# Kernel optimization log

Hardware: AMD Instinct MI355X
Metric: run time of the kernel (lower is better)

The kernel has to match this reference:

```python
"""Hybrid autoregressive decoder trunk of DEPTH layers.
Each layer: RMSNorm -> one combined input projection whose columns are split between
  (a) Mamba-2 SSD head group (z gate, x/B/C with depthwise causal conv, dt; chunked SSD scan; gated RMSNorm)
  (b) multi-scale causal pooling head group (4 channel groups, trailing means over 2/4/8/16 positions minus the token,
      per-group linear map, per-channel scale)
-> concatenation over head groups -> one output projection -> residual add;
RMSNorm -> gated MLP with a width-3 causal depthwise conv between up-projection and activation -> residual add;
per-layer input embedding p[i] projected to D_MODEL, times a sigmoid gate from the normalised residual -> residual add.
Final RMSNorm.
Inputs: x (BATCH, SEQ, D_MODEL), p (DEPTH, BATCH, SEQ, D_PLE), per-layer parameters stacked on a leading DEPTH axis.
Output: (BATCH, SEQ, D_MODEL).
"""
import math
import jax, jax.numpy as jnp
from jax import lax

D_MODEL = 1024
BATCH = 2
SEQ = 16384
DEPTH = 4

D_PLE = 256
SSD_WIDTH = 512
SSD_HEAD_DIM = 64
SSD_HEADS = SSD_WIDTH // SSD_HEAD_DIM
SSD_GROUPS = 2
SSD_STATE = 128
SSD_CONV = 4
SSD_CHUNK = 128
SSD_XBC = SSD_WIDTH + 2 * SSD_GROUPS * SSD_STATE
POOL_WINDOWS = (2, 4, 8, 16)
POOL_WIDTH = D_MODEL - SSD_WIDTH
POOL_GROUP = POOL_WIDTH // len(POOL_WINDOWS)
D_MIX = SSD_WIDTH + POOL_WIDTH
D_IN_PROJ = SSD_WIDTH + SSD_XBC + SSD_HEADS + POOL_WIDTH
D_FF = 2816
FFN_CONV = 3
EPS = 1e-6


def rmsnorm(x, g):
    xf = x.astype(jnp.float32)
    y = xf * lax.rsqrt(jnp.mean(xf * xf, axis=-1, keepdims=True) + EPS)
    return (y * g.astype(jnp.float32)).astype(x.dtype)


def causal_dwconv(x, w, b):
    k_taps = w.shape[0]
    s = x.shape[1]
    xp = jnp.pad(x, ((0, 0), (k_taps - 1, 0), (0, 0)))
    out = b + xp[:, 0:s] * w[0]
    for k in range(1, k_taps):
        out = out + xp[:, k:k + s] * w[k]
    return out


def segsum_exp(a):
    q = a.shape[-1]
    cs = jnp.cumsum(a, axis=-1)
    diff = cs[..., :, None] - cs[..., None, :]
    mask = jnp.tril(jnp.ones((q, q), dtype=bool))
    return jnp.exp(jnp.where(mask, diff, -jnp.inf))


def ssd_scan(x, dt, A, B, C):
    b, l, h, p = x.shape
    g, n = B.shape[-2:]
    e = h // g
    q = SSD_CHUNK
    c = l // q
    X = (x * dt[..., None]).reshape(b, c, q, g, e, p)
    a = (dt * A).reshape(b, c, q, g, e).transpose(0, 3, 4, 1, 2)
    Bc = B.reshape(b, c, q, g, n)
    Cc = C.reshape(b, c, q, g, n)
    a_cs = jnp.cumsum(a, axis=-1)
    CB = jnp.einsum('bclgn,bcsgn->bgcls', Cc, Bc)
    M = CB[:, :, None] * segsum_exp(a)
    y_diag = jnp.einsum('bgecls,bcsgep->bclgep', M, X)
    decay_states = jnp.exp(a_cs[..., -1:] - a_cs).transpose(0, 3, 4, 1, 2)
    states = jnp.einsum('bclgn,bclgep->bcgepn', Bc, X * decay_states[..., None])
    chunk_decay = jnp.exp(a_cs[..., -1])

    def step(s, inp):
        dec, st = inp
        return s * dec[..., None, None] + st, s

    init = jnp.zeros((b, g, e, p, n), jnp.float32)
    _, prev = lax.scan(step, init, (jnp.moveaxis(chunk_decay, -1, 0), jnp.moveaxis(states, 1, 0)))
    y_off = jnp.einsum('bclgn,cbgepn->bclgep', Cc, prev) * jnp.exp(a_cs).transpose(0, 3, 4, 1, 2)[..., None]
    return (y_diag + y_off).reshape(b, l, h, p)


def ssd_branch(z, xbc, dt_raw, conv_w, conv_b, dt_bias, a_log, d_skip, norm_g):
    b, s, _ = z.shape
    f32 = jnp.float32
    xbc = jax.nn.silu(causal_dwconv(xbc, conv_w, conv_b))
    xs, Bm, Cm = jnp.split(xbc, [SSD_WIDTH, SSD_WIDTH + SSD_GROUPS * SSD_STATE], axis=-1)
    dt = jax.nn.softplus(dt_raw.astype(f32) + dt_bias.astype(f32))
    A = -jnp.exp(a_log.astype(f32))
    xh = xs.astype(f32).reshape(b, s, SSD_HEADS, SSD_HEAD_DIM)
    y = ssd_scan(xh, dt, A,
                 Bm.astype(f32).reshape(b, s, SSD_GROUPS, SSD_STATE),
                 Cm.astype(f32).reshape(b, s, SSD_GROUPS, SSD_STATE))
    y = y + xh * d_skip.astype(f32)[:, None]
    y = y.reshape(b, s, SSD_WIDTH) * jax.nn.silu(z.astype(f32))
    gs = SSD_WIDTH // SSD_GROUPS
    y = rmsnorm(y.reshape(b, s, SSD_GROUPS, gs), norm_g.reshape(SSD_GROUPS, gs))
    return y.reshape(b, s, SSD_WIDTH).astype(z.dtype)


def pool_branch(u, pool_w, pool_scale):
    b, s, _ = u.shape
    f32 = jnp.float32
    uf = u.astype(f32).reshape(b, s, len(POOL_WINDOWS), POOL_GROUP)
    cs = jnp.cumsum(uf, axis=1)
    pos = jnp.arange(1, s + 1, dtype=f32)
    outs = []
    for gi, w in enumerate(POOL_WINDOWS):
        c = cs[:, :, gi]
        lag = jnp.pad(c, ((0, 0), (w, 0), (0, 0)))[:, :s]
        mean = (c - lag) / jnp.minimum(pos, float(w))[:, None]
        outs.append(mean - uf[:, :, gi])
    pooled = jnp.stack(outs, axis=2)
    mixed = jnp.einsum('bsgc,gcd->bsgd', pooled, pool_w.astype(f32))
    return (mixed.reshape(b, s, POOL_WIDTH) * pool_scale.astype(f32)).astype(u.dtype)


def conv_ffn(h, w_up, conv_w, conv_b, w_down):
    up = causal_dwconv(h @ w_up, conv_w, conv_b)
    gate, val = jnp.split(up, 2, axis=-1)
    return (jax.nn.gelu(gate) * val) @ w_down


def setup_inputs(seed: int = 0) -> dict:
    key = jax.random.key(seed)
    ks = jax.random.split(key, 24)
    f32 = jnp.float32
    L = DEPTH

    def nrm(k, shape, scale):
        return jax.random.normal(k, shape, f32) * scale

    def gain(k, shape):
        return 1.0 + 0.02 * jax.random.normal(k, shape, f32)

    dt0 = jnp.exp(jax.random.uniform(ks[5], (L, SSD_HEADS), f32, math.log(1e-3), math.log(1e-1)))
    return {
        'x': jax.random.normal(ks[0], (BATCH, SEQ, D_MODEL), f32),
        'p': jax.random.normal(ks[1], (DEPTH, BATCH, SEQ, D_PLE), f32),
        'mix_norm_g': gain(ks[2], (L, D_MODEL)),
        'w_in': nrm(ks[3], (L, D_MODEL, D_IN_PROJ), D_MODEL ** -0.5),
        'ssd_conv_w': nrm(ks[4], (L, SSD_CONV, SSD_XBC), SSD_CONV ** -0.5),
        'ssd_conv_b': nrm(ks[6], (L, SSD_XBC), 0.02),
        'ssd_dt_bias': dt0 + jnp.log(-jnp.expm1(-dt0)),
        'ssd_a_log': jnp.log(jax.random.uniform(ks[7], (L, SSD_HEADS), f32, 1.0, 16.0)),
        'ssd_d': gain(ks[8], (L, SSD_HEADS)),
        'ssd_norm_g': gain(ks[9], (L, SSD_WIDTH)),
        'pool_w': nrm(ks[10], (L, len(POOL_WINDOWS), POOL_GROUP, POOL_GROUP), POOL_GROUP ** -0.5),
        'pool_scale': gain(ks[11], (L, POOL_WIDTH)),
        'w_out': nrm(ks[12], (L, D_MIX, D_MODEL), D_MIX ** -0.5),
        'ffn_norm_g': gain(ks[13], (L, D_MODEL)),
        'ffn_w_up': nrm(ks[14], (L, D_MODEL, 2 * D_FF), D_MODEL ** -0.5),
        'ffn_conv_w': nrm(ks[15], (L, FFN_CONV, 2 * D_FF), FFN_CONV ** -0.5),
        'ffn_conv_b': nrm(ks[16], (L, 2 * D_FF), 0.02),
        'ffn_w_down': nrm(ks[17], (L, D_FF, D_MODEL), D_FF ** -0.5),
        'ple_norm_g': gain(ks[18], (L, D_MODEL)),
        'ple_w_gate': nrm(ks[19], (L, D_MODEL, D_MODEL), D_MODEL ** -0.5),
        'ple_w_proj': nrm(ks[20], (L, D_PLE, D_MODEL), D_PLE ** -0.5),
        'final_norm_g': gain(ks[21], (D_MODEL,)),
    }


def reference(x, p, mix_norm_g, w_in, ssd_conv_w, ssd_conv_b, ssd_dt_bias, ssd_a_log, ssd_d, ssd_norm_g,
              pool_w, pool_scale, w_out, ffn_norm_g, ffn_w_up, ffn_conv_w, ffn_conv_b, ffn_w_down,
              ple_norm_g, ple_w_gate, ple_w_proj, final_norm_g):
    h = x
    splits = [SSD_WIDTH, SSD_WIDTH + SSD_XBC, SSD_WIDTH + SSD_XBC + SSD_HEADS]
    for i in range(DEPTH):
        proj = rmsnorm(h, mix_norm_g[i]) @ w_in[i]
        z, xbc, dt_raw, u = jnp.split(proj, splits, axis=-1)
        y_ssd = ssd_branch(z, xbc, dt_raw, ssd_conv_w[i], ssd_conv_b[i], ssd_dt_bias[i],
                           ssd_a_log[i], ssd_d[i], ssd_norm_g[i])
        y_pool = pool_branch(u, pool_w[i], pool_scale[i])
        h = h + jnp.concatenate([y_ssd, y_pool], axis=-1) @ w_out[i]
        h = h + conv_ffn(rmsnorm(h, ffn_norm_g[i]), ffn_w_up[i], ffn_conv_w[i], ffn_conv_b[i], ffn_w_down[i])
        h = h + (p[i] @ ple_w_proj[i]) * jax.nn.sigmoid(rmsnorm(h, ple_norm_g[i]) @ ple_w_gate[i])
    return rmsnorm(h, final_norm_g)
```

## Files before the change

### kernel.hip

```cpp
#include <hip/hip_runtime.h>
#include <hip/hip_cooperative_groups.h>
#include <cstdio>
#include <cstdint>
namespace cg = cooperative_groups;
namespace pg8 {
#define PG8_LAS __attribute__((address_space(3)))
typedef unsigned short bf16_t;
typedef short bf16x8 __attribute__((ext_vector_type(8)));
typedef float f32x4 __attribute__((ext_vector_type(4)));
typedef unsigned u32x4 __attribute__((ext_vector_type(4)));
constexpr int BM = 256, BK = 64, HALF = 128, HTB = HALF * BK * 2  , STAGE_BYTES = 8 * HTB, NXCD = 8, WGM = 8;

__host__ __device__ __forceinline__ int lds_byte(int r, int c) { const int st = (r >> 4) * 2 + (c >> 5), rr = r & 15, cc = c & 31, ob = rr * 64 + cc * 2; return st * 1024 + (ob ^ (((ob >> 9) & 1) << 5)); }
__host__ __device__ __forceinline__ void stage_rc(int b, int& R, int& C) { const int st = b / 1024, sb = b % 1024, swz = sb ^ (((sb >> 9) & 1) << 5); R = (st >> 1) * 16 + swz / 64; C = (st & 1) * 32 + (swz % 64) / 2; }
__host__ __device__ __forceinline__ int perm32(int rho) { const int n = rho >> 4, i = rho & 15; return 8 * (i >> 2) + 4 * n + (i & 3); }

struct Unit { int pm, pn; };
struct Gemm { const bf16_t* A; const bf16_t* Bt; int M, N, K; };

struct StaticOrder {
    int nM, nN, nwg, G, c;
    __host__ __device__ void init(int M, int N, int G_, int c_) { nM = M / BM; nN = N / BM; nwg = nM * nN; G = G_; c = c_; }
    __host__ __device__ bool next(int i, Unit& u) const {
        const long L = (long)i * G + c; if (L >= nwg) return false;
        int wgid = (int)L; { const int q = nwg / NXCD, r = nwg % NXCD, xcd = wgid % NXCD, off = wgid / NXCD; wgid = (xcd < r ? xcd * (q + 1) : r * (q + 1) + (xcd - r) * q) + off; }
        const int nig = WGM * nN, gid = wgid / nig, fm = gid * WGM, gsz = (nM - fm) < WGM ? (nM - fm) : WGM;
        u.pm = fm + ((wgid % nig) % gsz); u.pn = (wgid % nig) / gsz; return true;
    }
    __device__ __forceinline__ void a_ready(const Unit&) const {}
    __device__ __forceinline__ void done(const Unit&) const {}
};
__device__ __forceinline__ unsigned cvt_pk_bf16(float lo, float hi) { unsigned r; asm volatile("v_cvt_pk_bf16_f32 %0, %1, %2" : "=v"(r) : "v"(lo), "v"(hi)); return r; }

template <class Epi, class Sched, bool ALIGN_EPI = false, bool SP2 = false>
__device__ __forceinline__ void gemm_phase(PG8_LAS unsigned char* lds, const Gemm g, const Sched& S, const Epi& E) {
    int tid_ = threadIdx.x; asm volatile("" : "+v"(tid_));
    const int tid = tid_, wid = __builtin_amdgcn_readfirstlane(tid >> 6), lane = tid & 63, wr = wid >> 2, wc = wid & 3, fr = lane & 15, fq = lane >> 4;
    int K_ = g.K; asm volatile("" : "+s"(K_));
    const int K = K_, nt = K / BK;
    unsigned voffA[2], voffB[2];
#pragma unroll
    for (int i = 0; i < 2; ++i) { int R, C; stage_rc(tid * 16 + i * 8192, R, C); const int Rb = Epi::PERM ? ((R & ~31) + perm32(R & 31)) : R;
        voffA[i] = (unsigned)(R * K + C) * 2u; voffB[i] = (unsigned)(Rb * K + C) * 2u; }
    const size_t kstep = (size_t)(BK * 2);
    const size_t hstep = (size_t)HALF * K * 2;
    const size_t tstep = 2 * hstep;
    const unsigned ldsw = (unsigned)wid * 1024u;
    const int aoff = lds_byte(wr * 64 + fr, fq * 8), boff = lds_byte(wc * 32 + fr, fq * 8);
#define PG8_SA(b, h) (((b) * 2 + (h)) * HTB)
#define PG8_SB(b, h) ((4 + (b) * 2 + (h)) * HTB)
#define PG8_STAGE(bufoff, gbase, voff) do { _Pragma("unroll") for (int _i = 0; _i < 2; ++_i) \
        __builtin_amdgcn_global_load_lds((const unsigned*)((const char*)(gbase) + (voff)[_i]), (PG8_LAS unsigned*)(lds + (bufoff) + ldsw + _i * 8192), 16, 0, 0); } while (0)
#define PG8_LDA(dst, b, h) do { _Pragma("unroll") for (int m = 0; m < 4; ++m) _Pragma("unroll") for (int k = 0; k < 2; ++k) dst[m][k] = *(const PG8_LAS bf16x8*)(lds + PG8_SA(b, h) + aoff + m * 2048 + k * 1024); } while (0)
#define PG8_LDB(dst, b, h) do { _Pragma("unroll") for (int n = 0; n < 2; ++n) _Pragma("unroll") for (int k = 0; k < 2; ++k) dst[n][k] = *(const PG8_LAS bf16x8*)(lds + PG8_SB(b, h) + boff + n * 2048 + k * 1024); } while (0)
#define PG8_MMA(ai, bj, At, Bt) do { __builtin_amdgcn_s_setprio(1); _Pragma("unroll") for (int m = 0; m < 4; ++m) _Pragma("unroll") for (int n = 0; n < 2; ++n) _Pragma("unroll") for (int k = 0; k < 2; ++k) \
        acc[ai][bj][m][n] = __builtin_amdgcn_mfma_f32_16x16x32_bf16(Bt[n][k], At[m][k], acc[ai][bj][m][n], 0, 0, 0); __builtin_amdgcn_s_setprio(0); } while (0)
#define PG8_WAIT_V(n) asm volatile("s_waitcnt vmcnt(" #n ")" ::: "memory")
#define PG8_WAIT_L(n) asm volatile("s_waitcnt lgkmcnt(" #n ")" ::: "memory")
#define PG8_BAR __builtin_amdgcn_s_barrier()
#define PG8_SCHED __builtin_amdgcn_sched_barrier(0)
    Unit cur, nxt; int ui = 0;
    if (!S.next(0, cur)) return;
    f32x4 acc[2][2][4][2];
#pragma unroll
    for (int a = 0; a < 2; ++a)
#pragma unroll
        for (int b = 0; b < 2; ++b)
#pragma unroll
            for (int m = 0; m < 4; ++m)
#pragma unroll
                for (int n = 0; n < 2; ++n) acc[a][b][m][n] = (f32x4){0.f, 0.f, 0.f, 0.f};
    bf16x8 At[4][2], B0[2][2], B1[2][2];
    const char* cA = (const char*)g.A + (size_t)cur.pm * tstep; const char* cB = (const char*)g.Bt + (size_t)cur.pn * tstep;
    S.a_ready(cur);
    if constexpr (SP2) {
        PG8_STAGE(PG8_SB(0, 0), cB, voffB); PG8_STAGE(PG8_SB(0, 1), cB + hstep, voffB); PG8_STAGE(PG8_SA(0, 0), cA, voffA); PG8_STAGE(PG8_SA(0, 1), cA + hstep, voffA);
        if (wr == 1) PG8_BAR;
        PG8_WAIT_V(2); PG8_BAR;
        PG8_STAGE(PG8_SB(1, 0), cB + kstep, voffB); PG8_STAGE(PG8_SA(1, 0), cA + kstep, voffA); PG8_STAGE(PG8_SB(1, 1), cB + hstep + kstep, voffB);
        PG8_WAIT_V(6); PG8_BAR;
    } else {
        PG8_STAGE(PG8_SB(0, 0), cB, voffB); PG8_STAGE(PG8_SA(0, 0), cA, voffA); PG8_STAGE(PG8_SB(0, 1), cB + hstep, voffB); PG8_STAGE(PG8_SA(0, 1), cA + hstep, voffA);
        if (wr == 1) PG8_BAR;
        PG8_WAIT_V(4); PG8_BAR;
        PG8_STAGE(PG8_SB(1, 0), cB + kstep, voffB); PG8_STAGE(PG8_SA(1, 0), cA + kstep, voffA); PG8_STAGE(PG8_SB(1, 1), cB + hstep + kstep, voffB);
        PG8_WAIT_V(6); PG8_BAR;
    }
    for (;;) {
        const bool has_next = S.next(ui + 1, nxt);
        const char* nA = has_next ? (const char*)g.A + (size_t)nxt.pm * tstep : cA; const char* nB = has_next ? (const char*)g.Bt + (size_t)nxt.pn * tstep : cB;
        for (int t = 0; t < nt; t += 2) {
            const bool last = (t == nt - 2);
            const char* a1 = cA + (size_t)(t + 1) * kstep;
            const char* a2 = last ? nA : cA + (size_t)(t + 2) * kstep; const char* b2 = last ? nB : cB + (size_t)(t + 2) * kstep;
            const char* a3 = a2 + kstep; const char* b3 = b2 + kstep;
            if (last && has_next) S.a_ready(nxt);
            if constexpr (SP2) {
            PG8_LDB(B0, 0, 0); PG8_LDB(B1, 0, 1); PG8_SCHED; PG8_LDA(At, 0, 0); PG8_STAGE(PG8_SA(1, 1), a1 + hstep, voffA);
            PG8_WAIT_V(8); PG8_WAIT_L(0); PG8_BAR; PG8_MMA(0, 0, At, B0); PG8_MMA(0, 1, At, B1); PG8_BAR; PG8_SCHED;
            PG8_LDA(At, 0, 1); PG8_STAGE(PG8_SB(0, 0), b2, voffB); PG8_STAGE(PG8_SB(0, 1), b2 + hstep, voffB); PG8_STAGE(PG8_SA(0, 0), a2, voffA);
            PG8_WAIT_V(8); PG8_WAIT_L(0); PG8_BAR; PG8_MMA(1, 0, At, B0); PG8_MMA(1, 1, At, B1); PG8_BAR; PG8_SCHED;
            PG8_LDB(B0, 1, 0); PG8_LDB(B1, 1, 1); PG8_SCHED; PG8_LDA(At, 1, 0); PG8_STAGE(PG8_SA(0, 1), a2 + hstep, voffA);
            PG8_WAIT_V(8); PG8_WAIT_L(0); PG8_BAR; PG8_MMA(0, 0, At, B0); PG8_MMA(0, 1, At, B1); PG8_BAR; PG8_SCHED;
            PG8_LDA(At, 1, 1); PG8_STAGE(PG8_SB(1, 0), b3, voffB); PG8_STAGE(PG8_SB(1, 1), b3 + hstep, voffB); PG8_STAGE(PG8_SA(1, 0), a3, voffA);
            PG8_WAIT_V(8); PG8_WAIT_L(0); PG8_BAR; PG8_MMA(1, 0, At, B0); PG8_MMA(1, 1, At, B1); PG8_BAR; PG8_SCHED;
            } else {
            PG8_LDB(B0, 0, 0); PG8_SCHED; PG8_LDA(At, 0, 0); PG8_STAGE(PG8_SA(1, 1), a1 + hstep, voffA);
            PG8_WAIT_L(8); PG8_BAR; PG8_WAIT_L(0); PG8_MMA(0, 0, At, B0); PG8_BAR; PG8_SCHED;
            PG8_LDB(B1, 0, 1); PG8_STAGE(PG8_SB(0, 0), b2, voffB);
            PG8_BAR; PG8_WAIT_L(0); PG8_MMA(0, 1, At, B1); PG8_BAR;
            PG8_LDA(At, 0, 1); PG8_STAGE(PG8_SA(0, 0), a2, voffA);
            PG8_BAR; PG8_WAIT_L(0); PG8_MMA(1, 0, At, B0); PG8_BAR; PG8_SCHED;
            PG8_STAGE(PG8_SB(0, 1), b2 + hstep, voffB);
            PG8_WAIT_V(6); PG8_BAR; PG8_MMA(1, 1, At, B1); PG8_BAR;
            PG8_LDB(B0, 1, 0); PG8_SCHED; PG8_LDA(At, 1, 0); PG8_STAGE(PG8_SA(0, 1), a2 + hstep, voffA);
            PG8_WAIT_L(8); PG8_BAR; PG8_WAIT_L(0); PG8_MMA(0, 0, At, B0); PG8_BAR; PG8_SCHED;
            PG8_LDB(B1, 1, 1); PG8_STAGE(PG8_SB(1, 0), b3, voffB);
            PG8_BAR; PG8_WAIT_L(0); PG8_MMA(0, 1, At, B1); PG8_BAR;
            PG8_LDA(At, 1, 1); PG8_STAGE(PG8_SA(1, 0), a3, voffA);
            PG8_BAR; PG8_WAIT_L(0); PG8_MMA(1, 0, At, B0); PG8_BAR; PG8_SCHED;
            PG8_STAGE(PG8_SB(1, 1), b3 + hstep, voffB);
            PG8_WAIT_V(6); PG8_BAR; PG8_MMA(1, 1, At, B1); PG8_BAR;
            }
        }
        if constexpr (ALIGN_EPI) { if (wr == 0) PG8_BAR; }
        if constexpr (!Epi::AFTER_DRAIN) { E(acc, cur, wr, wc, fr, fq); S.done(cur); }
        if (!has_next) break;
#pragma unroll
        for (int a = 0; a < 2; ++a)
#pragma unroll
            for (int b = 0; b < 2; ++b)
#pragma unroll
                for (int m = 0; m < 4; ++m)
#pragma unroll
                    for (int n = 0; n < 2; ++n) acc[a][b][m][n] = (f32x4){0.f, 0.f, 0.f, 0.f};
        cur = nxt; cA = nA; cB = nB; ++ui;
        if constexpr (ALIGN_EPI) { if (wr == 1) PG8_BAR; }
    }
    PG8_WAIT_V(0);
    if constexpr (!ALIGN_EPI) { if (wr == 0) PG8_BAR; }
    PG8_BAR;
    if constexpr (Epi::AFTER_DRAIN) { E.fused(acc, cur, wr, wc, fr, fq, lds, wid, lane); S.done(cur); }
#undef PG8_SA
#undef PG8_SB
#undef PG8_STAGE
#undef PG8_LDA
#undef PG8_LDB
#undef PG8_MMA
#undef PG8_WAIT_V
#undef PG8_WAIT_L
#undef PG8_BAR
#undef PG8_SCHED
}
}
#define LAS __attribute__((address_space(3)))
typedef pg8::bf16_t bf16_t; typedef pg8::bf16x8 bf16x8; typedef pg8::f32x4 f32x4; typedef pg8::u32x4 u32x4;
typedef float f32x16 __attribute__((ext_vector_type(16)));
typedef unsigned u32x2 __attribute__((ext_vector_type(2)));
typedef float f32x2 __attribute__((ext_vector_type(2)));
using pg8::cvt_pk_bf16;

constexpr int T = 32768, D = 1024, SEQ = 16384, NL = 4, NPROJ = 2048, DFF = 2816, DUP = 5632, DPLE = 256;
constexpr float EPS = 1e-6f;
constexpr size_t WIN = 0, WDT = WIN + (size_t)2048 * 1024, WOUT = WDT + (size_t)16 * 1024, WUP = WOUT + (size_t)1024 * 1024, WDOWN = WUP + (size_t)5632 * 1024,
                 WGATE = WDOWN + (size_t)1024 * 2816, WPLE = WGATE + (size_t)1024 * 1024, WPOOL = WPLE + (size_t)1024 * 256, WLAYER = WPOOL + (size_t)4 * 128 * 128;
constexpr size_t OFF_HB0 = 0, OFF_HB1 = OFF_HB0 + (size_t)T * D * 2, OFF_WT = OFF_HB1 + (size_t)T * D * 2, OFF_R = OFF_WT + WLAYER * 2 * NL,
                 OFF_ST = OFF_R + (size_t)T * NPROJ * 2, OFF_MIX = OFF_R + (size_t)T * DFF * 2, OFF_TAIL = OFF_MIX + (size_t)512 * 2 * DUP * 4,
                 OFF_PB = OFF_MIX + (size_t)T * D * 2, OFF_SS = OFF_PB + (size_t)T * DPLE * 2, OFF_DT = OFF_SS + (size_t)2 * T * 16 * 4,
                 OFF_CD = OFF_DT + (size_t)T * 8 * 4, OFF_BAR = OFF_CD + 8192, WS_END = OFF_BAR + 16384;
static_assert(OFF_ST + (size_t)2 * 128 * 8 * 64 * 128 * 2 <= OFF_MIX, "states must fit behind proj");
static_assert(WS_END <= (size_t)512 * 1024 * 1024, "workspace");
constexpr int LDS_BYTES = 147456;
constexpr int PIT = 136;

struct Params {
    const float *x, *p, *mix_g, *w_in, *conv_w, *conv_b, *dt_bias, *a_log, *d_skip, *norm_g, *pool_w, *pool_scale, *w_out, *ffn_g, *w_up, *fconv_w, *fconv_b, *w_down,
        *ple_g, *w_gate, *w_ple, *final_g;
    float* out; unsigned char* ws;
};

__device__ __forceinline__ float bf_lo(unsigned u) { return __uint_as_float(u << 16); }
__device__ __forceinline__ float bf_hi(unsigned u) { return __uint_as_float(u & 0xffff0000u); }
__device__ __forceinline__ float bf2f(bf16_t b) { return __uint_as_float(((unsigned)b) << 16); }
__device__ __forceinline__ bf16_t f2bf(float f) { return (bf16_t)(cvt_pk_bf16(f, 0.f) & 0xffffu); }
__device__ __forceinline__ float fast_sigmoid(float v) { return __builtin_amdgcn_rcpf(1.f + __builtin_amdgcn_exp2f(-1.4426950409f * v)); }
__device__ __forceinline__ float silu_f(float v) { return v * fast_sigmoid(v); }
__device__ __forceinline__ float gelu_tanh(float v) { const float t = v * (1.f + 0.044715f * v * v); return v * __builtin_amdgcn_rcpf(1.f + __builtin_amdgcn_exp2f(-2.302208198f * t)); }
__device__ __forceinline__ float softplus_f(float v) { return v > 20.f ? v : log1pf(__expf(v)); }
__device__ __forceinline__ float wave_sum(float v) {
#pragma unroll
    for (int o = 1; o < 64; o <<= 1) v += __shfl_xor(v, o);
    return v;
}
template <int CTRL> __device__ __forceinline__ float dppf(float v) { return __builtin_bit_cast(float, __builtin_amdgcn_update_dpp(0, __builtin_bit_cast(int, v), CTRL, 0xf, 0xf, true)); }
__device__ __forceinline__ float row_rstd(const float* ss, int row) {
    const f32x4* p = (const f32x4*)(ss + (size_t)row * 16);
    const f32x4 a = p[0], b = p[1], c = p[2], d = p[3];
    const float s = ((a.x + a.y) + (a.z + a.w)) + ((b.x + b.y) + (b.z + b.w)) + ((c.x + c.y) + (c.z + c.w)) + ((d.x + d.y) + (d.z + d.w));
    return rsqrtf(s * (1.f / 1024.f) + EPS);
}
__device__ __forceinline__ float row_rstd_coop(const float* ss, int row, int fq) {
    const f32x4 a = *(const f32x4*)(ss + (size_t)row * 16 + 4 * fq);
    float s = (a.x + a.y) + (a.z + a.w);
    s += __shfl_xor(s, 16); s += __shfl_xor(s, 32);
    return rsqrtf(s * (1.f / 1024.f) + EPS);
}
__device__ __forceinline__ void rstd8(const float* ss, int rbase, int fq, float (&rs)[2][4]) {
    f32x4 a[2][4];
#pragma unroll
    for (int ai = 0; ai < 2; ++ai)
#pragma unroll
        for (int m = 0; m < 4; ++m) a[ai][m] = *(const f32x4*)(ss + (size_t)(rbase + ai * 128 + m * 16) * 16 + 4 * fq);
#pragma unroll
    for (int ai = 0; ai < 2; ++ai)
#pragma unroll
        for (int m = 0; m < 4; ++m) { float s = (a[ai][m].x + a[ai][m].y) + (a[ai][m].z + a[ai][m].w); s += __shfl_xor(s, 16); s += __shfl_xor(s, 32); rs[ai][m] = rsqrtf(s * (1.f / 1024.f) + EPS); }
}
#define LDS_FENCE() asm volatile("s_waitcnt lgkmcnt(0)" ::: "memory")

struct EpiIn {
    static constexpr bool PERM = true, AFTER_DRAIN = false;
    bf16_t* O; const float* ss;
    __device__ __forceinline__ void operator()(const f32x4 (&acc)[2][2][4][2], const pg8::Unit& u, int wr, int wc, int fr, int fq) const {
        const int col0 = u.pn * 256 + wc * 32 + 8 * fq, rbase = u.pm * 256 + wr * 64 + fr;
        float rs[2][4]; rstd8(ss, rbase, fq, rs);
#pragma unroll
        for (int ai = 0; ai < 2; ++ai)
#pragma unroll
            for (int m = 0; m < 4; ++m) {
                const int row = rbase + ai * 128 + m * 16; const float r1 = rs[ai][m];
                bf16_t* rowp = O + (size_t)row * NPROJ + col0;
#pragma unroll
                for (int bj = 0; bj < 2; ++bj) { const f32x4 v0 = acc[ai][bj][m][0] * r1, v1 = acc[ai][bj][m][1] * r1;
                    u32x4 w; w.x = cvt_pk_bf16(v0[0], v0[1]); w.y = cvt_pk_bf16(v0[2], v0[3]); w.z = cvt_pk_bf16(v1[0], v1[1]); w.w = cvt_pk_bf16(v1[2], v1[3]);
                    *(u32x4*)(rowp + bj * 128) = w; } }
    }
};
struct EpiQ {
    static constexpr bool PERM = true, AFTER_DRAIN = false;
    bf16_t* O;
    __device__ __forceinline__ void operator()(const f32x4 (&acc)[2][2][4][2], const pg8::Unit& u, int wr, int wc, int fr, int fq) const {
        const int col0 = u.pn * 256 + wc * 32 + 8 * fq;
#pragma unroll
        for (int ai = 0; ai < 2; ++ai)
#pragma unroll
            for (int m = 0; m < 4; ++m) {
                const int row = u.pm * 256 + ai * 128 + wr * 64 + m * 16 + fr; bf16_t* rowp = O + (size_t)row * D + col0;
#pragma unroll
                for (int bj = 0; bj < 2; ++bj) { const f32x4 v0 = acc[ai][bj][m][0], v1 = acc[ai][bj][m][1];
                    u32x4 w; w.x = cvt_pk_bf16(v0[0], v0[1]); w.y = cvt_pk_bf16(v0[2], v0[3]); w.z = cvt_pk_bf16(v1[0], v1[1]); w.w = cvt_pk_bf16(v1[2], v1[3]);
                    *(u32x4*)(rowp + bj * 128) = w; } }
    }
};
template <bool GATE> struct EpiRes {
    static constexpr bool PERM = false, AFTER_DRAIN = false;
    const bf16_t* rin; bf16_t* hb; float* ssw; const float* ssr; const bf16_t* q;
    __device__ __forceinline__ void operator()(const f32x4 (&acc)[2][2][4][2], const pg8::Unit& u, int wr, int wc, int fr, int fq) const {
        constexpr int MB = GATE ? 2 : 4;
        const int col0 = u.pn * 256 + wc * 32 + 4 * fq, rbase = u.pm * 256 + wr * 64 + fr;
        float rs[2][4];
        if (GATE) rstd8(ssr, rbase, fq, rs);
#pragma unroll
        for (int ai = 0; ai < 2; ++ai)
#pragma unroll
            for (int mb = 0; mb < 4; mb += MB) {
                u32x2 hv[MB][4], qv[MB][4];
#pragma unroll
                for (int mm = 0; mm < MB; ++mm)
#pragma unroll
                    for (int c = 0; c < 4; ++c) { const size_t off = (size_t)(rbase + ai * 128 + (mb + mm) * 16) * D + col0 + (c >> 1) * 128 + (c & 1) * 16;
                        hv[mm][c] = *(const u32x2*)(rin + off); if (GATE) qv[mm][c] = *(const u32x2*)(q + off); }
#pragma unroll
                for (int mm = 0; mm < MB; ++mm) { const int m = mb + mm, row = rbase + ai * 128 + m * 16; float sq = 0.f;
#pragma unroll
                    for (int c = 0; c < 4; ++c) { const size_t off = (size_t)row * D + col0 + (c >> 1) * 128 + (c & 1) * 16;
                        const u32x2 hh = hv[mm][c]; f32x4 v = {bf_lo(hh.x), bf_hi(hh.x), bf_lo(hh.y), bf_hi(hh.y)}; const f32x4 a = acc[ai][c >> 1][m][c & 1];
                        if (GATE) { const float r1 = rs[ai][m]; const u32x2 qq = qv[mm][c];
                            v[0] += bf_lo(qq.x) * fast_sigmoid(a[0] * r1); v[1] += bf_hi(qq.x) * fast_sigmoid(a[1] * r1);
                            v[2] += bf_lo(qq.y) * fast_sigmoid(a[2] * r1); v[3] += bf_hi(qq.y) * fast_sigmoid(a[3] * r1); }
                        else v += a;
                        u32x2 w; w.x = cvt_pk_bf16(v[0], v[1]); w.y = cvt_pk_bf16(v[2], v[3]); *(u32x2*)(hb + off) = w;
                        const float r0 = bf_lo(w.x), r1v = bf_hi(w.x), r2 = bf_lo(w.y), r3 = bf_hi(w.y);
                        sq += (r0 * r0 + r1v * r1v) + (r2 * r2 + r3 * r3); }
                    sq += __shfl_xor(sq, 16); sq += __shfl_xor(sq, 32);
                    if (fq == 0) ssw[(size_t)row * 16 + u.pn * 4 + wc] = sq; } }
    }
};
struct UpOrder : pg8::StaticOrder {
    const float* cw; const float* cb; LAS float* pbuf; mutable int na;
    __device__ __forceinline__ void a_ready(const pg8::Unit& u) const {
        const int t = threadIdx.x, qd = t >> 6, c = 2 * (t & 63);
        const float* src = ((qd & 3) == 3 ? cb : cw + (size_t)(qd & 3) * DUP) + (qd >> 2) * DFF + u.pn * 128 + c;
        const f32x2 v = *(const f32x2*)src;
        *(LAS f32x2*)(pbuf + (na & 1) * 1024 + qd * 128 + c) = v;
        ++na;
    }
};
struct EpiUp {
    static constexpr bool PERM = true, AFTER_DRAIN = false;
    bf16_t* act; const float* ss; const LAS float* pbuf; float* head; float* tail; mutable int ne;
    __device__ __forceinline__ void operator()(const f32x4 (&acc)[2][2][4][2], const pg8::Unit& u, int wr, int wc, int fr, int fq) const {
        const LAS float* pp = pbuf + (ne & 1) * 1024 + wc * 32 + 8 * fq; ++ne;
        const int jg0 = u.pn * 128 + wc * 32 + 8 * fq, rb0 = u.pm * 256 + wr * 64 + fr;
        float rs[2][4]; rstd8(ss, rb0, fq, rs);
#pragma unroll
        for (int ai = 0; ai < 2; ++ai) {
            const int rbase = rb0 + ai * 128, strip = u.pm * 4 + ai * 2 + wr;
            unsigned ow[4][4];
#pragma unroll
            for (int nj = 0; nj < 4; ++nj) {
                const int n = nj >> 1, j0 = 2 * (nj & 1), cl = 4 * n + j0, jg = jg0 + cl;
                const f32x2 w0g = *(const LAS f32x2*)(pp + cl), w1g = *(const LAS f32x2*)(pp + 128 + cl), w2g = *(const LAS f32x2*)(pp + 256 + cl), bg = *(const LAS f32x2*)(pp + 384 + cl);
                const f32x2 w0v = *(const LAS f32x2*)(pp + 512 + cl), w1v = *(const LAS f32x2*)(pp + 640 + cl), w2v = *(const LAS f32x2*)(pp + 768 + cl), bv = *(const LAS f32x2*)(pp + 896 + cl);
                f32x2 pg = {0.f, 0.f}, pv = {0.f, 0.f};
#pragma unroll
                for (int m = 0; m < 4; ++m) {
                    const float r1 = rs[ai][m];
                    const f32x2 xg = {acc[ai][0][m][n][j0] * r1, acc[ai][0][m][n][j0 + 1] * r1}, xv = {acc[ai][1][m][n][j0] * r1, acc[ai][1][m][n][j0 + 1] * r1};
                    if (m == 0 && fr < 2) { float* hp = head + ((size_t)(strip * 2 + fr)) * DUP + jg; *(f32x2*)hp = xg; *(f32x2*)(hp + DFF) = xv; }
                    if (m == 3 && fr >= 14) { float* tp = tail + ((size_t)(strip * 2 + fr - 14)) * DUP + jg; *(f32x2*)tp = xg; *(f32x2*)(tp + DFF) = xv; }
                    float o[2];
#pragma unroll
                    for (int j = 0; j < 2; ++j) {
                        const float g1 = dppf<0x111>(xg[j]) + dppf<0x10F>(pg[j]), g2 = dppf<0x112>(xg[j]) + dppf<0x10E>(pg[j]);
                        const float v1 = dppf<0x111>(xv[j]) + dppf<0x10F>(pv[j]), v2 = dppf<0x112>(xv[j]) + dppf<0x10E>(pv[j]);
                        const float cgv = bg[j] + w0g[j] * g2 + w1g[j] * g1 + w2g[j] * xg[j];
                        const float cvv = bv[j] + w0v[j] * v2 + w1v[j] * v1 + w2v[j] * xv[j];
                        o[j] = gelu_tanh(cgv) * cvv; }
                    ow[m][nj] = cvt_pk_bf16(o[0], o[1]);
                    pg = xg; pv = xv; } }
#pragma unroll
            for (int m = 0; m < 4; ++m)
                if (!(m == 0 && fr < 2)) { u32x4 w; w.x = ow[m][0]; w.y = ow[m][1]; w.z = ow[m][2]; w.w = ow[m][3]; *(u32x4*)(act + (size_t)(rbase + 16 * m) * DFF + jg0) = w; } }
    }
};
__device__ __forceinline__ void tr_item(const float* W, int ldw, bf16_t* WT, int Kd, int k0, int n0, int sc0, const float* kscale, const float* nscale, LAS float* scr, int lane) {
#pragma unroll 8
    for (int i = 0; i < 32; ++i) { const int kk = 2 * i + (lane >> 5); float v = W[(size_t)(k0 + kk) * ldw + sc0 + (lane & 31)]; if (kscale) v *= kscale[k0 + kk]; scr[kk * 33 + (lane & 31)] = v; }
    LDS_FENCE();
    const int c = lane & 7;
#pragma unroll
    for (int j = 0; j < 4; ++j) { const int n = (lane >> 3) + 8 * j; const LAS float* s = scr + (8 * c) * 33 + n; const float ns = nscale ? nscale[sc0 + n] : 1.f;
        u32x4 o; o.x = cvt_pk_bf16(s[0] * ns, s[33] * ns); o.y = cvt_pk_bf16(s[2 * 33] * ns, s[3 * 33] * ns); o.z = cvt_pk_bf16(s[4 * 33] * ns, s[5 * 33] * ns); o.w = cvt_pk_bf16(s[6 * 33] * ns, s[7 * 33] * ns);
        *(u32x4*)(WT + (size_t)(n0 + n) * Kd + k0 + 8 * c) = o; }
    LDS_FENCE();
}
__device__ __forceinline__ void phase0(const Params& P, LAS unsigned char* lds, int G, int bid) {
    int tid_ = threadIdx.x; asm volatile("" : "+v"(tid_)); const int tid = tid_, lane = tid & 63, wave = tid >> 6;
    bf16_t* wt = (bf16_t*)(P.ws + OFF_WT);
    LAS float* scr = (LAS float*)(lds + wave * 8704);
    const int gw = bid * 8 + wave, NGW = G * 8;
    constexpr int IPL = 1024 + 512 + 2816 + 1408 + 512 + 128 + 32;
    for (int it = gw; it < NL * IPL; it += NGW) {
        const int l = it / IPL; int r = it % IPL;
        bf16_t* wl = wt + (size_t)l * WLAYER;
        const float* W; int ldw, Kd, kb, nb, sc0; bf16_t* WT; const float* ks = nullptr; const float* ns = nullptr;
        if (r < 1024) { W = P.w_in + (size_t)l * 1024 * 2056; ldw = 2056; Kd = 1024; WT = wl + WIN; ks = P.mix_g + l * 1024; kb = r / 64; nb = r % 64; sc0 = 32 * nb < 1536 ? 32 * nb : 32 * nb + 8; }
        else if ((r -= 1024) < 512) { W = P.w_out + (size_t)l * 1024 * 1024; ldw = 1024; Kd = 1024; WT = wl + WOUT; kb = r / 32; nb = r % 32; sc0 = 32 * nb; }
        else if ((r -= 512) < 2816) { W = P.w_up + (size_t)l * 1024 * DUP; ldw = DUP; Kd = 1024; WT = wl + WUP; ks = P.ffn_g + l * 1024; kb = r / 176; nb = r % 176;
            const int n0 = 32 * nb, pn = n0 >> 8, rr = n0 & 255; sc0 = rr < 128 ? 128 * pn + rr : DFF + 128 * pn + (rr - 128); }
        else if ((r -= 2816) < 1408) { W = P.w_down + (size_t)l * DFF * 1024; ldw = 1024; Kd = DFF; WT = wl + WDOWN; kb = r / 32; nb = r % 32; sc0 = 32 * nb; }
        else if ((r -= 1408) < 512) { W = P.w_gate + (size_t)l * 1024 * 1024; ldw = 1024; Kd = 1024; WT = wl + WGATE; ks = P.ple_g + l * 1024; kb = r / 32; nb = r % 32; sc0 = 32 * nb; }
        else if ((r -= 512) < 128) { W = P.w_ple + (size_t)l * DPLE * 1024; ldw = 1024; Kd = DPLE; WT = wl + WPLE; kb = r / 32; nb = r % 32; sc0 = 32 * nb; }
        else { r -= 128; const int gi = r >> 3, rr = r & 7; kb = rr >> 2; nb = rr & 3; W = P.pool_w + (size_t)(l * 4 + gi) * 128 * 128; ldw = 128; Kd = 128; WT = wl + WPOOL + gi * 128 * 128;
            ns = P.pool_scale + l * 512 + gi * 128; sc0 = 32 * nb; }
        tr_item(W, ldw, WT, Kd, 64 * kb, 32 * nb, sc0, ks, ns, scr, lane);
    }
    for (int idx = bid * 512 + tid; idx < NL * 16 * 1024; idx += G * 512) {
        const int l = idx >> 14, j = (idx >> 10) & 15, k = idx & 1023;
        const float v = j < 8 ? P.w_in[(size_t)l * 1024 * 2056 + (size_t)k * 2056 + 1536 + j] * P.mix_g[l * 1024 + k] : 0.f;
        wt[(size_t)l * WLAYER + WDT + j * 1024 + k] = f2bf(v);
    }
    bf16_t* hb0 = (bf16_t*)(P.ws + OFF_HB0); float* ss0 = (float*)(P.ws + OFF_SS);
    for (int row = gw; row < T; row += NGW) {
        const f32x4* xr = (const f32x4*)(P.x + (size_t)row * D) + lane; float s = 0.f;
#pragma unroll
        for (int j = 0; j < 4; ++j) { const f32x4 v = xr[64 * j]; s += (v.x * v.x + v.y * v.y) + (v.z * v.z + v.w * v.w);
            u32x2 w; w.x = cvt_pk_bf16(v.x, v.y); w.y = cvt_pk_bf16(v.z, v.w); *(u32x2*)(hb0 + (size_t)row * D + 4 * lane + 256 * j) = w; }
        s = wave_sum(s);
        if (lane < 16) ss0[(size_t)row * 16 + lane] = lane == 0 ? s : 0.f;
    }
}

#define MFMA32(a, b, c) __builtin_amdgcn_mfma_f32_32x32x16_bf16((a), (b), (c), 0, 0, 0)
__device__ __forceinline__ void conv8x2(const bf16_t* proj, long row0, int tl0, bool seqstart, int pcol, const float* cw, const float* cb, int xch, float (&o0)[8], float (&o1)[8]) {
    unsigned v[11];
#pragma unroll
    for (int i = 0; i < 11; ++i) { const int tl = tl0 - 3 + i; v[i] = (tl >= 0 || !seqstart) ? *(const unsigned*)(proj + (size_t)(row0 + tl) * NPROJ + pcol) : 0u; }
    const f32x2 w0 = *(const f32x2*)(cw + xch), w1 = *(const f32x2*)(cw + 1024 + xch), w2 = *(const f32x2*)(cw + 2048 + xch), w3 = *(const f32x2*)(cw + 3072 + xch), bb = *(const f32x2*)(cb + xch);
#pragma unroll
    for (int i = 0; i < 8; ++i) {
        const float a = bb.x + w0.x * bf_lo(v[i]) + w1.x * bf_lo(v[i + 1]) + w2.x * bf_lo(v[i + 2]) + w3.x * bf_lo(v[i + 3]);
        const float b = bb.y + w0.y * bf_hi(v[i]) + w1.y * bf_hi(v[i + 1]) + w2.y * bf_hi(v[i + 2]) + w3.y * bf_hi(v[i + 3]);
        o0[i] = silu_f(a); o1[i] = silu_f(b); }
}
__device__ __forceinline__ float chunk_cumsum(LAS float* dtT, LAS float* acs, int wave, int lane, float Ah) {
    float last = 0.f;
    if (wave < 4) {
        const float a0 = dtT[wave * 128 + 2 * lane] * Ah, a1 = dtT[wave * 128 + 2 * lane + 1] * Ah; float v = a0 + a1;
#pragma unroll
        for (int o = 1; o < 64; o <<= 1) { const float t = __shfl_up(v, o); if (lane >= o) v += t; }
        acs[wave * 128 + 2 * lane] = v - a1; acs[wave * 128 + 2 * lane + 1] = v;
        last = __shfl(v, 63);
    }
    return last;
}
struct SsdCtx { const bf16_t* proj; const bf16_t* hb; const float* ss; const bf16_t* wdt; const float* cw; const float* cb; const float* dt_bias; const float* a_log; const float* d_skip; const float* norm_g;
                bf16_t* states; float* dtbuf; float* cdecay; bf16_t* mix; const bf16_t* pwt; };

__device__ __forceinline__ void ssd_s1_job(const SsdCtx& C, LAS unsigned char* lds, int b, int c, int g) {
    int tid_ = threadIdx.x; asm volatile("" : "+v"(tid_)); const int tid = tid_, lane = tid & 63, wave = tid >> 6;
    LAS bf16_t* XdT = (LAS bf16_t*)lds; LAS bf16_t* BT = (LAS bf16_t*)(lds + 256 * PIT * 2);
    LAS float* dtT = (LAS float*)(lds + 139264); LAS float* acs = dtT + 512;
    const long row0 = (long)b * SEQ + c * 128;
    {
        pg8::f32x4 acc = {0.f, 0.f, 0.f, 0.f};
        const bf16_t* ar = C.hb + (size_t)(row0 + 16 * wave + (lane & 15)) * D + 8 * (lane >> 4);
        const bf16_t* br = C.wdt + (size_t)(lane & 15) * D + 8 * (lane >> 4);
#pragma unroll 1
        for (int kb = 0; kb < 4; ++kb) {
            bf16x8 a[8], bb[8];
#pragma unroll
            for (int i = 0; i < 8; ++i) { a[i] = __builtin_nontemporal_load((const bf16x8*)(ar + 256 * kb + 32 * i)); bb[i] = *(const bf16x8*)(br + 256 * kb + 32 * i); }
#pragma unroll
            for (int i = 0; i < 8; ++i) acc = __builtin_amdgcn_mfma_f32_16x16x32_bf16(a[i], bb[i], acc, 0, 0, 0);
        }
        const int head = lane & 15;
        if (head >= 4 * g && head < 4 * g + 4) {
            const float bias = C.dt_bias[head];
#pragma unroll
            for (int rg = 0; rg < 4; ++rg) { const int tok = 16 * wave + 4 * (lane >> 4) + rg; const float rs = row_rstd(C.ss, (int)(row0 + tok));
                const float dt = softplus_f(acc[rg] * rs + bias); dtT[(head - 4 * g) * 128 + tok] = dt; C.dtbuf[(size_t)(row0 + tok) * 8 + head] = dt; } }
    }
    __syncthreads();
    {
        const float Ah = wave < 4 ? -__expf(C.a_log[4 * g + wave]) : 0.f;
        const float last = chunk_cumsum(dtT, acs, wave, lane, Ah);
        if (wave < 4 && lane == 0) C.cdecay[(size_t)(b * 128 + c) * 8 + 4 * g + wave] = __expf(last);
    }
    __syncthreads();
    for (int idx = tid; idx < 192 * 16; idx += 512) {
        const int cp = idx % 192, r = idx / 192; const bool isx = cp < 128;
        const int xch = isx ? g * 256 + 2 * cp : 512 + g * 128 + 2 * (cp - 128);
        float o0[8], o1[8];
        conv8x2(C.proj, row0, 8 * r, c == 0, 512 + xch, C.cw, C.cb, xch, o0, o1);
        if (isx) { const int hh = cp >> 5; const float al = acs[hh * 128 + 127];
#pragma unroll
            for (int i = 0; i < 8; ++i) { const float sc = dtT[hh * 128 + 8 * r + i] * __expf(al - acs[hh * 128 + 8 * r + i]); o0[i] *= sc; o1[i] *= sc; } }
        LAS bf16_t* dst = isx ? XdT + (2 * cp) * PIT + 8 * r : BT + (2 * (cp - 128)) * PIT + 8 * r;
        u32x4 w0, w1; w0.x = cvt_pk_bf16(o0[0], o0[1]); w0.y = cvt_pk_bf16(o0[2], o0[3]); w0.z = cvt_pk_bf16(o0[4], o0[5]); w0.w = cvt_pk_bf16(o0[6], o0[7]);
        w1.x = cvt_pk_bf16(o1[0], o1[1]); w1.y = cvt_pk_bf16(o1[2], o1[3]); w1.z = cvt_pk_bf16(o1[4], o1[5]); w1.w = cvt_pk_bf16(o1[6], o1[7]);
        *(LAS u32x4*)dst = w0; *(LAS u32x4*)(dst + PIT) = w1;
    }
    __syncthreads();
    {
        const int hh = wave >> 1, nh = wave & 1, r = lane & 31, hq = lane >> 5;
        f32x16 acc[2][2];
#pragma unroll
        for (int i = 0; i < 2; ++i)
#pragma unroll
            for (int j = 0; j < 2; ++j)
#pragma unroll
                for (int e = 0; e < 16; ++e) acc[i][j][e] = 0.f;
#pragma unroll 2
        for (int ks = 0; ks < 8; ++ks) {
            bf16x8 a[2], bb[2];
#pragma unroll
            for (int i = 0; i < 2; ++i) { a[i] = *(const LAS bf16x8*)(XdT + (64 * hh + 32 * i + r) * PIT + 16 * ks + 8 * hq); bb[i] = *(const LAS bf16x8*)(BT + (64 * nh + 32 * i + r) * PIT + 16 * ks + 8 * hq); }
#pragma unroll
            for (int i = 0; i < 2; ++i)
#pragma unroll
                for (int j = 0; j < 2; ++j) acc[i][j] = MFMA32(a[i], bb[j], acc[i][j]);
        }
        bf16_t* st = C.states + ((size_t)(b * 128 + c) * 8 + 4 * g + hh) * 64 * 128;
#pragma unroll
        for (int i = 0; i < 2; ++i)
#pragma unroll
            for (int j = 0; j < 2; ++j)
#pragma unroll
                for (int e = 0; e < 16; ++e) { const int p = 32 * i + (e & 3) + 8 * (e >> 2) + 4 * hq, n = 64 * nh + 32 * j + r; st[p * 128 + n] = f2bf(acc[i][j][e]); }
    }
    __syncthreads();
}

template <int W> __device__ __forceinline__ void pool_fill(const bf16_t* proj, long row0, bool seqstart, int gi, LAS bf16_t* Pl, int tid) {
    const int cp = tid & 63, run = tid >> 6, pcol = 1536 + gi * 128 + 2 * cp;
    float u0[31], u1[31];
#pragma unroll
    for (int i = 0; i < 31; ++i) { const int tl = 16 * run - 15 + i; const unsigned v = (tl >= 0 || !seqstart) ? *(const unsigned*)(proj + (size_t)(row0 + tl) * NPROJ + pcol) : 0u; u0[i] = bf_lo(v); u1[i] = bf_hi(v); }
    float s0 = 0.f, s1 = 0.f;
#pragma unroll
    for (int j = 1; j < W; ++j) { s0 += u0[15 - j]; s1 += u1[15 - j]; }
#pragma unroll
    for (int i = 0; i < 16; ++i) {
        s0 += u0[15 + i]; s1 += u1[15 + i];
        const int tl = 16 * run + i; const float dv = seqstart ? (float)(tl + 1 < W ? tl + 1 : W) : (float)W; const float inv = 1.f / dv;
        *(LAS unsigned*)(Pl + tl * PIT + 2 * cp) = cvt_pk_bf16(s0 * inv - u0[15 + i], s1 * inv - u1[15 + i]);
        s0 -= u0[15 + i - (W - 1)]; s1 -= u1[15 + i - (W - 1)];
    }
}
__device__ __forceinline__ void pool_job(const SsdCtx& C, LAS unsigned char* lds, int tb, int gi) {
    int tid_ = threadIdx.x; asm volatile("" : "+v"(tid_)); const int tid = tid_, lane = tid & 63, wave = tid >> 6;
    LAS bf16_t* Pl = (LAS bf16_t*)lds; LAS bf16_t* Wp = (LAS bf16_t*)(lds + 128 * PIT * 2);
    const long row0 = (long)tb * 128; const bool seqstart = (tb & 127) == 0;
    for (int i = tid; i < 2048; i += 512) { const int d = i >> 4, c8 = i & 15; *(LAS u32x4*)(Wp + d * PIT + 8 * c8) = *(const u32x4*)(C.pwt + (size_t)gi * 16384 + d * 128 + 8 * c8); }
    if (gi == 0) pool_fill<2>(C.proj, row0, seqstart, gi, Pl, tid); else if (gi == 1) pool_fill<4>(C.proj, row0, seqstart, gi, Pl, tid);
    else if (gi == 2) pool_fill<8>(C.proj, row0, seqstart, gi, Pl, tid); else pool_fill<16>(C.proj, row0, seqstart, gi, Pl, tid);
    __syncthreads();
    {
        const int mi = wave >> 1, r = lane & 31, hq = lane >> 5;
        f32x16 acc[2];
#pragma unroll
        for (int j = 0; j < 2; ++j)
#pragma unroll
            for (int e = 0; e < 16; ++e) acc[j][e] = 0.f;
#pragma unroll 2
        for (int ks = 0; ks < 8; ++ks) {
            const bf16x8 a = *(const LAS bf16x8*)(Pl + (32 * mi + r) * PIT + 16 * ks + 8 * hq);
#pragma unroll
            for (int j = 0; j < 2; ++j) { const int ni = 2 * (wave & 1) + j; const bf16x8 bb = *(const LAS bf16x8*)(Wp + (32 * ni + r) * PIT + 16 * ks + 8 * hq); acc[j] = MFMA32(a, bb, acc[j]); }
        }
#pragma unroll
        for (int j = 0; j < 2; ++j) { const int ni = 2 * (wave & 1) + j;
#pragma unroll
            for (int e = 0; e < 16; ++e) { const int tl = 32 * mi + (e & 3) + 8 * (e >> 2) + 4 * hq; C.mix[(size_t)(row0 + tl) * D + 512 + gi * 128 + 32 * ni + r] = f2bf(acc[j][e]); } }
    }
    __syncthreads();
}

__device__ __forceinline__ void scan_phase(bf16_t* states, const float* cdecay, int G, int bid) {
    int tid_ = threadIdx.x; asm volatile("" : "+v"(tid_));
    for (int idx = bid * 512 + tid_; idx < 2 * 8 * 64 * 128; idx += G * 512) {
        const int n = idx & 127, p = (idx >> 7) & 63, h = (idx >> 13) & 7, b = idx >> 16;
        bf16_t* sp = states + ((size_t)b * 128 * 8 + h) * 8192 + p * 128 + n; const float* dp = cdecay + (size_t)b * 128 * 8 + h;
        float s = 0.f;
        for (int c0 = 0; c0 < 128; c0 += 16) {
            float v[16], d[16];
#pragma unroll
            for (int i = 0; i < 16; ++i) { v[i] = bf2f(sp[(size_t)(c0 + i) * 8 * 8192]); d[i] = dp[(c0 + i) * 8]; }
#pragma unroll
            for (int i = 0; i < 16; ++i) { sp[(size_t)(c0 + i) * 8 * 8192] = f2bf(s); s = s * d[i] + v[i]; }
        }
    }
}
__device__ __forceinline__ void ssd_s3_job(const SsdCtx& C, LAS unsigned char* lds, int b, int c, int g) {
    int tid_ = threadIdx.x; asm volatile("" : "+v"(tid_)); const int tid = tid_, lane = tid & 63, wave = tid >> 6;
    LAS bf16_t* Cn = (LAS bf16_t*)lds; LAS bf16_t* CBm = (LAS bf16_t*)(lds + 128 * PIT * 2); LAS bf16_t* Bn = (LAS bf16_t*)(lds + 256 * PIT * 2); LAS bf16_t* XT = Bn;
    LAS float* dtT = (LAS float*)(lds + 139264); LAS float* acs = dtT + 512; LAS float* red = dtT + 1024;
    const long row0 = (long)b * SEQ + c * 128;
    { const int tok = tid >> 2, hh = tid & 3; dtT[hh * 128 + tok] = C.dtbuf[(size_t)(row0 + tok) * 8 + 4 * g + hh]; }
    __syncthreads();
    { const float Ah = wave < 4 ? -__expf(C.a_log[4 * g + wave]) : 0.f; (void)chunk_cumsum(dtT, acs, wave, lane, Ah); }
    for (int idx = tid; idx < 128 * 16; idx += 512) {
        const int cp = idx & 127, r = idx >> 7; const bool isB = cp < 64;
        const int xch = isB ? 512 + g * 128 + 2 * cp : 768 + g * 128 + 2 * (cp - 64);
        float o0[8], o1[8];
        conv8x2(C.proj, row0, 8 * r, c == 0, 512 + xch, C.cw, C.cb, xch, o0, o1);
        LAS bf16_t* dst = (isB ? Bn + 2 * cp : Cn + 2 * (cp - 64)) + (8 * r) * PIT;
#pragma unroll
        for (int i = 0; i < 8; ++i) *(LAS unsigned*)(dst + i * PIT) = cvt_pk_bf16(o0[i], o1[i]);
    }
    __syncthreads();
    {
        const int mi = wave >> 1, r = lane & 31, hq = lane >> 5;
        f32x16 acc[2];
#pragma unroll
        for (int j = 0; j < 2; ++j)
#pragma unroll
            for (int e = 0; e < 16; ++e) acc[j][e] = 0.f;
#pragma unroll 2
        for (int ks = 0; ks < 8; ++ks) {
            const bf16x8 a = *(const LAS bf16x8*)(Cn + (32 * mi + r) * PIT + 16 * ks + 8 * hq);
#pragma unroll
            for (int j = 0; j < 2; ++j) { const int ni = 2 * (wave & 1) + j; const bf16x8 bb = *(const LAS bf16x8*)(Bn + (32 * ni + r) * PIT + 16 * ks + 8 * hq); acc[j] = MFMA32(a, bb, acc[j]); }
        }
#pragma unroll
        for (int j = 0; j < 2; ++j) { const int ni = 2 * (wave & 1) + j;
#pragma unroll
            for (int e = 0; e < 16; ++e) { const int l = 32 * mi + (e & 3) + 8 * (e >> 2) + 4 * hq; CBm[l * PIT + 32 * ni + r] = f2bf(acc[j][e]); } }
    }
    __syncthreads();
    for (int idx = tid; idx < 128 * 16; idx += 512) {
        const int cp = idx & 127, r = idx >> 7; const int xch = g * 256 + 2 * cp;
        float o0[8], o1[8];
        conv8x2(C.proj, row0, 8 * r, c == 0, 512 + xch, C.cw, C.cb, xch, o0, o1);
        LAS bf16_t* dst = XT + (2 * cp) * PIT + 8 * r;
        u32x4 w0, w1; w0.x = cvt_pk_bf16(o0[0], o0[1]); w0.y = cvt_pk_bf16(o0[2], o0[3]); w0.z = cvt_pk_bf16(o0[4], o0[5]); w0.w = cvt_pk_bf16(o0[6], o0[7]);
        w1.x = cvt_pk_bf16(o1[0], o1[1]); w1.y = cvt_pk_bf16(o1[2], o1[3]); w1.z = cvt_pk_bf16(o1[4], o1[5]); w1.w = cvt_pk_bf16(o1[6], o1[7]);
        *(LAS u32x4*)dst = w0; *(LAS u32x4*)(dst + PIT) = w1;
    }
    __syncthreads();
    const int hh = wave >> 1, lh = wave & 1, r = lane & 31, hq = lane >> 5, h = 4 * g + hh;
    f32x16 acc[2][2];
#pragma unroll
    for (int i = 0; i < 2; ++i)
#pragma unroll
        for (int j = 0; j < 2; ++j)
#pragma unroll
            for (int e = 0; e < 16; ++e) acc[i][j][e] = 0.f;
    {
        const bf16_t* pv = C.states + ((size_t)(b * 128 + c) * 8 + h) * 64 * 128;
#pragma unroll 2
        for (int ks = 0; ks < 8; ++ks) {
            bf16x8 a[2], bb[2];
#pragma unroll
            for (int i = 0; i < 2; ++i) { a[i] = *(const bf16x8*)(pv + (32 * i + r) * 128 + 16 * ks + 8 * hq); bb[i] = *(const LAS bf16x8*)(Cn + (64 * lh + 32 * i + r) * PIT + 16 * ks + 8 * hq); }
#pragma unroll
            for (int i = 0; i < 2; ++i)
#pragma unroll
                for (int j = 0; j < 2; ++j) acc[i][j] = MFMA32(a[i], bb[j], acc[i][j]);
        }
#pragma unroll
        for (int j = 0; j < 2; ++j) { const float el = __expf(acs[hh * 128 + 64 * lh + 32 * j + r]);
#pragma unroll
            for (int i = 0; i < 2; ++i)
#pragma unroll
                for (int e = 0; e < 16; ++e) acc[i][j][e] *= el; }
    }
#pragma unroll
    for (int li = 0; li < 2; ++li) {
        const int l = 64 * lh + 32 * li + r; const float al = acs[hh * 128 + l];
        const int nks = 4 * lh + 2 * li + 2;
        for (int ks = 0; ks < nks; ++ks) {
            const int s0 = 16 * ks + 8 * hq;
            const u32x4 cb = *(const LAS u32x4*)(CBm + l * PIT + s0);
            const f32x4 as0 = *(const LAS f32x4*)(acs + hh * 128 + s0), as1 = *(const LAS f32x4*)(acs + hh * 128 + s0 + 4);
            const f32x4 d0 = *(const LAS f32x4*)(dtT + hh * 128 + s0), d1 = *(const LAS f32x4*)(dtT + hh * 128 + s0 + 4);
            float m[8];
            m[0] = bf_lo(cb.x) * __expf(al - as0[0]) * d0[0]; m[1] = bf_hi(cb.x) * __expf(al - as0[1]) * d0[1];
            m[2] = bf_lo(cb.y) * __expf(al - as0[2]) * d0[2]; m[3] = bf_hi(cb.y) * __expf(al - as0[3]) * d0[3];
            m[4] = bf_lo(cb.z) * __expf(al - as1[0]) * d1[0]; m[5] = bf_hi(cb.z) * __expf(al - as1[1]) * d1[1];
            m[6] = bf_lo(cb.w) * __expf(al - as1[2]) * d1[2]; m[7] = bf_hi(cb.w) * __expf(al - as1[3]) * d1[3];
#pragma unroll
            for (int j = 0; j < 8; ++j) m[j] = (s0 + j <= l) ? m[j] : 0.f;
            u32x4 mw; mw.x = cvt_pk_bf16(m[0], m[1]); mw.y = cvt_pk_bf16(m[2], m[3]); mw.z = cvt_pk_bf16(m[4], m[5]); mw.w = cvt_pk_bf16(m[6], m[7]);
            const bf16x8 mf = __builtin_bit_cast(bf16x8, mw);
#pragma unroll
            for (int pi = 0; pi < 2; ++pi) { const bf16x8 a = *(const LAS bf16x8*)(XT + (64 * hh + 32 * pi + r) * PIT + s0); acc[pi][li] = MFMA32(a, mf, acc[pi][li]); }
        }
    }
    const float Dh = C.d_skip[h];
    float sq[2] = {0.f, 0.f};
#pragma unroll
    for (int li = 0; li < 2; ++li) { const int l = 64 * lh + 32 * li + r;
#pragma unroll
        for (int pi = 0; pi < 2; ++pi)
#pragma unroll
            for (int e4 = 0; e4 < 4; ++e4) { const int p0 = 32 * pi + 8 * e4 + 4 * hq;
                const u32x2 zz = *(const u32x2*)(C.proj + (size_t)(row0 + l) * NPROJ + g * 256 + hh * 64 + p0);
                const float zf[4] = {bf_lo(zz.x), bf_hi(zz.x), bf_lo(zz.y), bf_hi(zz.y)};
#pragma unroll
                for (int k = 0; k < 4; ++k) { const float xs = bf2f(XT[(64 * hh + p0 + k) * PIT + l]); float y = acc[pi][li][4 * e4 + k] + xs * Dh; y *= silu_f(zf[k]); acc[pi][li][4 * e4 + k] = y; sq[li] += y * y; } }
        sq[li] += __shfl_xor(sq[li], 32);
        if (hq == 0) red[hh * 128 + l] = sq[li]; }
    __syncthreads();
#pragma unroll
    for (int li = 0; li < 2; ++li) { const int l = 64 * lh + 32 * li + r;
        const float rstd = rsqrtf((red[l] + red[128 + l] + red[256 + l] + red[384 + l]) * (1.f / 256.f) + EPS);
#pragma unroll
        for (int pi = 0; pi < 2; ++pi)
#pragma unroll
            for (int e4 = 0; e4 < 4; ++e4) { const int p0 = 32 * pi + 8 * e4 + 4 * hq, ch = g * 256 + hh * 64 + p0;
                const f32x4 ng = *(const f32x4*)(C.norm_g + ch);
                u32x2 w; w.x = cvt_pk_bf16(acc[pi][li][4 * e4] * rstd * ng[0], acc[pi][li][4 * e4 + 1] * rstd * ng[1]); w.y = cvt_pk_bf16(acc[pi][li][4 * e4 + 2] * rstd * ng[2], acc[pi][li][4 * e4 + 3] * rstd * ng[3]);
                *(u32x2*)(C.mix + (size_t)(row0 + l) * D + ch) = w; } }
    __syncthreads();
}

__device__ __forceinline__ void fixup_phase(const Params& P, int l, bf16_t* act, const float* head, const float* tail, bf16_t* pb, int G, int bid) {
    const float* cw = P.fconv_w + (size_t)l * 3 * DUP; const float* cb = P.fconv_b + (size_t)l * DUP;
    int tid_ = threadIdx.x; asm volatile("" : "+v"(tid_)); const int gt = bid * 512 + tid_, NT = G * 512;
    for (int idx = gt; idx < 512 * DFF; idx += NT) {
        const int s = idx / DFF, j = idx % DFF; const bool first = (s & 255) == 0;
        float o[2];
        float cvals[2][2];
#pragma unroll
        for (int gv = 0; gv < 2; ++gv) { const int col = j + gv * DFF;
            const float tm2 = first ? 0.f : tail[(size_t)((s - 1) * 2) * DUP + col], tm1 = first ? 0.f : tail[(size_t)((s - 1) * 2 + 1) * DUP + col];
            const float h0 = head[(size_t)(s * 2) * DUP + col], h1 = head[(size_t)(s * 2 + 1) * DUP + col];
            const float w0 = cw[col], w1 = cw[DUP + col], w2 = cw[2 * DUP + col], bb = cb[col];
            cvals[gv][0] = bb + w0 * tm2 + w1 * tm1 + w2 * h0; cvals[gv][1] = bb + w0 * tm1 + w1 * h0 + w2 * h1; }
        o[0] = gelu_tanh(cvals[0][0]) * cvals[1][0]; o[1] = gelu_tanh(cvals[0][1]) * cvals[1][1];
        act[(size_t)(64 * s) * DFF + j] = f2bf(o[0]); act[(size_t)(64 * s + 1) * DFF + j] = f2bf(o[1]);
    }
    const f32x4* ps = (const f32x4*)(P.p + (size_t)l * T * DPLE);
    for (int idx = gt; idx < T * DPLE / 4; idx += NT) { const f32x4 v = ps[idx]; u32x2 w; w.x = cvt_pk_bf16(v.x, v.y); w.y = cvt_pk_bf16(v.z, v.w); *(u32x2*)(pb + (size_t)idx * 4) = w; }
}

#define XB_TMO      128
#define XB_XCNT(j)  (256  + 64 * (j))
#define XB_XSUB(j)  (1280 + 64 * (j))
#define XB_XGEN(j)  (2304 + 64 * (j))
#define XB_TOP      3328
#define XB_TOPGEN   3392
#define XCD_BAR_WORDS 3456
#define XB_SPIN_CAP (1u << 18)

__device__ __forceinline__ unsigned xb_ld(unsigned* p)              { return __hip_atomic_load(p, __ATOMIC_RELAXED, __HIP_MEMORY_SCOPE_AGENT); }
__device__ __forceinline__ unsigned xb_add(unsigned* p, unsigned v) { return __hip_atomic_fetch_add(p, v, __ATOMIC_RELAXED, __HIP_MEMORY_SCOPE_AGENT); }
__device__ __forceinline__ unsigned xb_xcc_id() { return (unsigned)__builtin_amdgcn_s_getreg((3 << 11) | 20) & 0xFu; }
#define XB_SPIN(cond, bar) do { unsigned _sp = 0; while (cond) { __builtin_amdgcn_s_sleep(1); \
    if ((++_sp & 255u) == 0u) { if (xb_ld(&(bar)[XB_TMO])) break; if (_sp > XB_SPIN_CAP) { atomicAdd(&(bar)[XB_TMO], 1u); break; } } } } while (0)

struct XcdBarrier {
    unsigned* bar; unsigned x;
    volatile LAS unsigned* st;
};

__device__ __forceinline__ XcdBarrier xcd_barrier_post(unsigned* bar, volatile LAS unsigned* st) {
    XcdBarrier b; b.bar = bar; b.x = xb_xcc_id(); b.st = st;
    if (threadIdx.x == 0) (void)xb_add(&bar[XB_XCNT(b.x)], 1u);
    return b;
}
__device__ __forceinline__ void xcd_barrier_complete(unsigned* bar, unsigned x, unsigned& nloc, unsigned& nx) {
    const unsigned G = gridDim.x * gridDim.y * gridDim.z;
    unsigned sum, cnt, mine, sp = 0u;
    for (;;) {
        sum = 0u; cnt = 0u; mine = 0u;
#pragma unroll
        for (unsigned j = 0; j < 16; ++j) { const unsigned c = xb_ld(&bar[XB_XCNT(j)]); sum += c; cnt += (c > 0u) ? 1u : 0u; mine = (j == x) ? c : mine; }
        if (sum == G) break;
        __builtin_amdgcn_s_sleep(1);
        if ((++sp & 255u) == 0u) { if (xb_ld(&bar[XB_TMO])) break; if (sp > XB_SPIN_CAP) { atomicAdd(&bar[XB_TMO], 1u); break; } }
    }
    nloc = mine > 0u ? mine : 1u; nx = cnt > 0u ? cnt : 1u;
}

__device__ __forceinline__ void xcd_barrier(const XcdBarrier& b) {
    asm volatile("s_waitcnt vmcnt(0)" ::: "memory");
    __syncthreads();
    if (threadIdx.x == 0) {
        unsigned* bar = b.bar;
        __builtin_amdgcn_s_waitcnt(0);
        unsigned nloc = b.st[0], nx = b.st[1];
        if (nloc == 0u) { xcd_barrier_complete(bar, b.x, nloc, nx); b.st[0] = nloc; b.st[1] = nx; }
        const unsigned old = xb_add(&bar[XB_XSUB(b.x)], 1u);
        const unsigned gen = old / nloc;
        if (old + 1u == (gen + 1u) * nloc) {
            __builtin_amdgcn_fence(__ATOMIC_RELEASE, "agent");
            asm volatile("s_waitcnt vmcnt(0)" ::: "memory");
            const unsigned og = xb_add(&bar[XB_TOP], 1u);
            const unsigned tg = og / nx;
            if (og + 1u == (tg + 1u) * nx) xb_add(&bar[XB_TOPGEN], 1u);
            else XB_SPIN(xb_ld(&bar[XB_TOPGEN]) == tg, bar);
            __builtin_amdgcn_fence(__ATOMIC_ACQUIRE, "agent");
            xb_add(&bar[XB_XGEN(b.x)], 1u);
            asm volatile("s_waitcnt vmcnt(0)" ::: "memory");
        } else {
            XB_SPIN(xb_ld(&bar[XB_XGEN(b.x)]) == gen, bar);
            __builtin_amdgcn_fence(__ATOMIC_ACQUIRE, "agent");
            asm volatile("s_waitcnt vmcnt(0)" ::: "memory");
        }
    }
    __syncthreads();
}


__global__ __launch_bounds__(512, 2) void hymba_fwd(Params P) {
    extern __shared__ __attribute__((aligned(16))) unsigned char shm[];
    LAS unsigned char* lds = (LAS unsigned char*)shm;
    cg::grid_group grid = cg::this_grid();
    const int G = (int)gridDim.x, bid = (int)blockIdx.x;
    bf16_t* hbuf[2] = {(bf16_t*)(P.ws + OFF_HB0), (bf16_t*)(P.ws + OFF_HB1)};
    float* ssbuf[2] = {(float*)(P.ws + OFF_SS), (float*)(P.ws + OFF_SS) + (size_t)T * 16};
    bf16_t* wt = (bf16_t*)(P.ws + OFF_WT);
    bf16_t* proj = (bf16_t*)(P.ws + OFF_R); bf16_t* act = proj; bf16_t* states = (bf16_t*)(P.ws + OFF_ST);
    bf16_t* mix = (bf16_t*)(P.ws + OFF_MIX); bf16_t* qb = mix; float* head = (float*)(P.ws + OFF_MIX); float* tail = (float*)(P.ws + OFF_TAIL);
    bf16_t* pb = (bf16_t*)(P.ws + OFF_PB); float* dtbuf = (float*)(P.ws + OFF_DT); float* cdecay = (float*)(P.ws + OFF_CD);
    pg8::StaticOrder S;
    volatile LAS unsigned* xst = (volatile LAS unsigned*)(lds + LDS_BYTES - 16);
    if (threadIdx.x == 0) { xst[0] = 0u; xst[1] = 0u; }
    __syncthreads();
    const XcdBarrier xb = xcd_barrier_post((unsigned*)(P.ws + OFF_BAR), xst);

    phase0(P, lds, G, bid);
    grid.sync();
    int cur = 0;
#pragma unroll 1
    for (int l = 0; l < NL; ++l) {
        const bf16_t* wl = wt + (size_t)l * WLAYER;
        bf16_t* hb = cur ? hbuf[1] : hbuf[0]; bf16_t* hbn = cur ? hbuf[0] : hbuf[1];
        float* ss = cur ? ssbuf[1] : ssbuf[0]; float* ssn = cur ? ssbuf[0] : ssbuf[1];
        { S.init(T, NPROJ, G, bid); EpiIn E{proj, ss}; pg8::gemm_phase<EpiIn, pg8::StaticOrder, true, true>(lds, pg8::Gemm{hb, wl + WIN, T, NPROJ, D}, S, E); }
        xcd_barrier(xb);
        SsdCtx C{proj, hb, ss, wl + WDT, P.conv_w + (size_t)l * 4 * 1024, P.conv_b + (size_t)l * 1024, P.dt_bias + l * 8, P.a_log + l * 8, P.d_skip + l * 8, P.norm_g + l * 512,
                 states, dtbuf, cdecay, mix, wl + WPOOL};
        for (int job = bid; job < 512 + 1024; job += G) {
            if (job < 512) ssd_s1_job(C, lds, job >> 8, (job >> 1) & 127, job & 1);
            else { const int j = job - 512; pool_job(C, lds, j >> 2, j & 3); }
        }
        xcd_barrier(xb);
        scan_phase(states, cdecay, G, bid);
        xcd_barrier(xb);
        for (int job = bid; job < 512; job += G) ssd_s3_job(C, lds, job >> 8, (job >> 1) & 127, job & 1);
        xcd_barrier(xb);
        { S.init(T, D, G, bid); EpiRes<false> E{hb, hb, ss, nullptr, nullptr}; pg8::gemm_phase<EpiRes<false>, pg8::StaticOrder, true, true>(lds, pg8::Gemm{mix, wl + WOUT, T, D, D}, S, E); }
        xcd_barrier(xb);
        { UpOrder SU; SU.init(T, DUP, G, bid); SU.cw = P.fconv_w + (size_t)l * 3 * DUP; SU.cb = P.fconv_b + (size_t)l * DUP; SU.pbuf = (LAS float*)(lds + 131072); SU.na = 0;
          EpiUp E{act, ss, (const LAS float*)(lds + 131072), head, tail, 0}; pg8::gemm_phase<EpiUp, UpOrder, true, true>(lds, pg8::Gemm{hb, wl + WUP, T, DUP, D}, SU, E); }
        xcd_barrier(xb);
        fixup_phase(P, l, act, head, tail, pb, G, bid);
        xcd_barrier(xb);
        { S.init(T, D, G, bid); EpiRes<false> E{hb, hb, ss, nullptr, nullptr}; pg8::gemm_phase<EpiRes<false>, pg8::StaticOrder, true, true>(lds, pg8::Gemm{act, wl + WDOWN, T, D, DFF}, S, E); }
        { S.init(T, D, G, bid); EpiQ E{qb}; pg8::gemm_phase<EpiQ, pg8::StaticOrder, true, true>(lds, pg8::Gemm{pb, wl + WPLE, T, D, DPLE}, S, E); }
        xcd_barrier(xb);
        { S.init(T, D, G, bid); EpiRes<true> E{hb, hbn, ssn, ss, qb}; pg8::gemm_phase<EpiRes<true>, pg8::StaticOrder, true, true>(lds, pg8::Gemm{hb, wl + WGATE, T, D, D}, S, E); }
        xcd_barrier(xb);
        cur ^= 1;
    }
    {
        const int lane = threadIdx.x & 63, wave = threadIdx.x >> 6;
        const float* ss = cur ? ssbuf[1] : ssbuf[0]; const bf16_t* hb = cur ? hbuf[1] : hbuf[0];
        for (int row = bid * 8 + wave; row < T; row += G * 8) {
            const float rs = row_rstd(ss, row); const u32x2* hr = (const u32x2*)(hb + (size_t)row * D) + lane; f32x4* xr = (f32x4*)(P.out + (size_t)row * D) + lane; const f32x4* gr = (const f32x4*)P.final_g + lane;
#pragma unroll
            for (int j = 0; j < 4; ++j) { const u32x2 hh = hr[64 * j]; const f32x4 gg = gr[64 * j]; f32x4 v = {bf_lo(hh.x), bf_hi(hh.x), bf_lo(hh.y), bf_hi(hh.y)}; v = v * rs * gg; xr[64 * j] = v; }
        }
    }
}

extern "C" void kernel_launch(void* const* d_in, const int* in_sizes, int n_in, void* d_out, int out_size, void* d_ws, size_t ws_size, hipStream_t stream) {
    static int grid = 0;
    if (grid == 0) {
        if (n_in != 22 || ws_size < WS_END) { fprintf(stderr, "kernel_launch: unexpected inputs (n_in %d, ws %zu, need %zu)\n", n_in, ws_size, (size_t)WS_END); grid = -1; return; }
        int dev = 0, cus = 0, per_cu = 0;
        (void)hipGetDevice(&dev); (void)hipDeviceGetAttribute(&cus, hipDeviceAttributeMultiprocessorCount, dev);
        if (hipFuncSetAttribute((const void*)hymba_fwd, hipFuncAttributeMaxDynamicSharedMemorySize, LDS_BYTES) != hipSuccess) { fprintf(stderr, "kernel_launch: hipFuncSetAttribute failed\n"); grid = -1; return; }
        if (hipOccupancyMaxActiveBlocksPerMultiprocessor(&per_cu, (const void*)hymba_fwd, 512, LDS_BYTES) != hipSuccess || per_cu < 1) { fprintf(stderr, "kernel_launch: occupancy query says %d blocks per CU\n", per_cu); per_cu = 1; }
        (void)hipGetLastError();
        grid = cus;
    }
    if (grid < 0) return;
    Params p{};
    const float** pp = (const float**)&p;
    for (int i = 0; i < 22; ++i) pp[i] = (const float*)d_in[i];
    p.out = (float*)d_out; p.ws = (unsigned char*)d_ws;
    if (hipMemsetAsync((char*)d_ws + OFF_BAR, 0, 16384, stream) != hipSuccess) { fprintf(stderr, "kernel_launch: memset failed\n"); return; }
    void* args[] = {&p};
    hipError_t e = hipLaunchCooperativeKernel((const void*)hymba_fwd, dim3(grid), dim3(512), args, LDS_BYTES, stream);
    if (e != hipSuccess) fprintf(stderr, "cooperative launch failed: %s (grid %d)\n", hipGetErrorString(e), grid);
}
```

Baseline: 5.099 ms.

## Precompute row rstd into LDS, batch conv loads, prefetch states, hoist PLE conversion

The input-projection and up-projection GEMMs now compute each row's RMS reciprocal once per tile in the A-ready hook and store it in LDS, so every wave no longer reloads the sum-of-squares from global memory. SSD conv loops are split into a load stage and an apply stage so several global loads are in flight before use. Chunk states are prefetched ahead of the MFMA loop, and the fixup loop is vectorised and unrolled by two. The GELU is vectorised, and the per-layer conversion of p to bf16 moves into phase 0 for all layers at once, using the output buffer as scratch. This raises register and LDS pressure and relies on the output buffer being overwritten only at the end.

```diff
diff --git a/kernel.hip b/kernel.hip
--- a/kernel.hip
+++ b/kernel.hip
@@ -216,19 +216,26 @@
 #pragma unroll
         for (int m = 0; m < 4; ++m) { float s = (a[ai][m].x + a[ai][m].y) + (a[ai][m].z + a[ai][m].w); s += __shfl_xor(s, 16); s += __shfl_xor(s, 32); rs[ai][m] = rsqrtf(s * (1.f / 1024.f) + EPS); }
 }
+__device__ __forceinline__ void rstd4(const float* ss, int rbase, int fq, float (&rs)[4]) {
+    f32x4 a[4];
+#pragma unroll
+    for (int m = 0; m < 4; ++m) a[m] = *(const f32x4*)(ss + (size_t)(rbase + m * 16) * 16 + 4 * fq);
+#pragma unroll
+    for (int m = 0; m < 4; ++m) { float s = (a[m].x + a[m].y) + (a[m].z + a[m].w); s += __shfl_xor(s, 16); s += __shfl_xor(s, 32); rs[m] = rsqrtf(s * (1.f / 1024.f) + EPS); }
+}
 #define LDS_FENCE() asm volatile("s_waitcnt lgkmcnt(0)" ::: "memory")
 
 struct EpiIn {
     static constexpr bool PERM = true, AFTER_DRAIN = false;
-    bf16_t* O; const float* ss;
+    bf16_t* O; const LAS float* rsbuf; mutable int ne;
     __device__ __forceinline__ void operator()(const f32x4 (&acc)[2][2][4][2], const pg8::Unit& u, int wr, int wc, int fr, int fq) const {
         const int col0 = u.pn * 256 + wc * 32 + 8 * fq, rbase = u.pm * 256 + wr * 64 + fr;
-        float rs[2][4]; rstd8(ss, rbase, fq, rs);
+        const LAS float* rp = rsbuf + (ne & 1) * 256 + wr * 64 + fr; ++ne;
 #pragma unroll
         for (int ai = 0; ai < 2; ++ai)
 #pragma unroll
             for (int m = 0; m < 4; ++m) {
-                const int row = rbase + ai * 128 + m * 16; const float r1 = rs[ai][m];
+                const int row = rbase + ai * 128 + m * 16; const float r1 = rp[ai * 128 + m * 16];
                 bf16_t* rowp = O + (size_t)row * NPROJ + col0;
 #pragma unroll
                 for (int bj = 0; bj < 2; ++bj) { const f32x4 v0 = acc[ai][bj][m][0] * r1, v1 = acc[ai][bj][m][1] * r1;
@@ -286,26 +293,36 @@
                     if (fq == 0) ssw[(size_t)row * 16 + u.pn * 4 + wc] = sq; } }
     }
 };
-struct UpOrder : pg8::StaticOrder {
-    const float* cw; const float* cb; LAS float* pbuf; mutable int na;
+template <bool UP> struct RsOrder : pg8::StaticOrder {
+    const float* ss; LAS float* rsbuf; const float* cw; const float* cb; LAS float* pbuf; mutable int na;
     __device__ __forceinline__ void a_ready(const pg8::Unit& u) const {
-        const int t = threadIdx.x, qd = t >> 6, c = 2 * (t & 63);
-        const float* src = ((qd & 3) == 3 ? cb : cw + (size_t)(qd & 3) * DUP) + (qd >> 2) * DFF + u.pn * 128 + c;
-        const f32x2 v = *(const f32x2*)src;
-        *(LAS f32x2*)(pbuf + (na & 1) * 1024 + qd * 128 + c) = v;
-        ++na;
+        int t = threadIdx.x; asm volatile("" : "+v"(t));
+        const int par = na & 1; ++na;
+        if (UP) { const int qd = t >> 6, c = 2 * (t & 63);
+            const float* src = ((qd & 3) == 3 ? cb : cw + (size_t)(qd & 3) * DUP) + (qd >> 2) * DFF + u.pn * 128 + c;
+            const f32x2 v = *(const f32x2*)src;
+            *(LAS f32x2*)(pbuf + par * 1024 + qd * 128 + c) = v; }
+        if (t < 256) { rsbuf[par * 256 + t] = row_rstd(ss, u.pm * 256 + t); }
     }
 };
+__device__ __forceinline__ f32x2 gelu_tanh2(f32x2 v) {
+    const f32x2 t = v * (v * v * 0.044715f + 1.0f), a = t * (-2.302208198f);
+    f32x2 e; e.x = __builtin_amdgcn_exp2f(a.x); e.y = __builtin_amdgcn_exp2f(a.y);
+    const f32x2 d = e + 1.0f; f32x2 r; r.x = __builtin_amdgcn_rcpf(d.x); r.y = __builtin_amdgcn_rcpf(d.y);
+    return v * r;
+}
 struct EpiUp {
     static constexpr bool PERM = true, AFTER_DRAIN = false;
-    bf16_t* act; const float* ss; const LAS float* pbuf; float* head; float* tail; mutable int ne;
+    bf16_t* act; const LAS float* rsbuf; const LAS float* pbuf; float* head; float* tail; mutable int ne;
     __device__ __forceinline__ void operator()(const f32x4 (&acc)[2][2][4][2], const pg8::Unit& u, int wr, int wc, int fr, int fq) const {
-        const LAS float* pp = pbuf + (ne & 1) * 1024 + wc * 32 + 8 * fq; ++ne;
+        const LAS float* pp = pbuf + (ne & 1) * 1024 + wc * 32 + 8 * fq; const LAS float* rp = rsbuf + (ne & 1) * 256 + wr * 64 + fr; ++ne;
         const int jg0 = u.pn * 128 + wc * 32 + 8 * fq, rb0 = u.pm * 256 + wr * 64 + fr;
-        float rs[2][4]; rstd8(ss, rb0, fq, rs);
 #pragma unroll
         for (int ai = 0; ai < 2; ++ai) {
             const int rbase = rb0 + ai * 128, strip = u.pm * 4 + ai * 2 + wr;
+            float rs[4];
+#pragma unroll
+            for (int m = 0; m < 4; ++m) rs[m] = rp[ai * 128 + m * 16];
             unsigned ow[4][4];
 #pragma unroll
             for (int nj = 0; nj < 4; ++nj) {
@@ -315,19 +332,20 @@
                 f32x2 pg = {0.f, 0.f}, pv = {0.f, 0.f};
 #pragma unroll
                 for (int m = 0; m < 4; ++m) {
-                    const float r1 = rs[ai][m];
-                    const f32x2 xg = {acc[ai][0][m][n][j0] * r1, acc[ai][0][m][n][j0 + 1] * r1}, xv = {acc[ai][1][m][n][j0] * r1, acc[ai][1][m][n][j0 + 1] * r1};
+                    const float r1 = rs[m];
+                    const f32x2 ag = {acc[ai][0][m][n][j0], acc[ai][0][m][n][j0 + 1]}, av = {acc[ai][1][m][n][j0], acc[ai][1][m][n][j0 + 1]};
+                    const f32x2 xg = ag * r1, xv = av * r1;
                     if (m == 0 && fr < 2) { float* hp = head + ((size_t)(strip * 2 + fr)) * DUP + jg; *(f32x2*)hp = xg; *(f32x2*)(hp + DFF) = xv; }
                     if (m == 3 && fr >= 14) { float* tp = tail + ((size_t)(strip * 2 + fr - 14)) * DUP + jg; *(f32x2*)tp = xg; *(f32x2*)(tp + DFF) = xv; }
-                    float o[2];
-#pragma unroll
-                    for (int j = 0; j < 2; ++j) {
-                        const float g1 = dppf<0x111>(xg[j]) + dppf<0x10F>(pg[j]), g2 = dppf<0x112>(xg[j]) + dppf<0x10E>(pg[j]);
-                        const float v1 = dppf<0x111>(xv[j]) + dppf<0x10F>(pv[j]), v2 = dppf<0x112>(xv[j]) + dppf<0x10E>(pv[j]);
-                        const float cgv = bg[j] + w0g[j] * g2 + w1g[j] * g1 + w2g[j] * xg[j];
-                        const float cvv = bv[j] + w0v[j] * v2 + w1v[j] * v1 + w2v[j] * xv[j];
-                        o[j] = gelu_tanh(cgv) * cvv; }
-                    ow[m][nj] = cvt_pk_bf16(o[0], o[1]);
+                    f32x2 g1, g2, v1, v2;
+                    g1.x = dppf<0x111>(xg.x) + dppf<0x10F>(pg.x); g1.y = dppf<0x111>(xg.y) + dppf<0x10F>(pg.y);
+                    g2.x = dppf<0x112>(xg.x) + dppf<0x10E>(pg.x); g2.y = dppf<0x112>(xg.y) + dppf<0x10E>(pg.y);
+                    v1.x = dppf<0x111>(xv.x) + dppf<0x10F>(pv.x); v1.y = dppf<0x111>(xv.y) + dppf<0x10F>(pv.y);
+                    v2.x = dppf<0x112>(xv.x) + dppf<0x10E>(pv.x); v2.y = dppf<0x112>(xv.y) + dppf<0x10E>(pv.y);
+                    const f32x2 cgv = w2g * xg + (w1g * g1 + (w0g * g2 + bg));
+                    const f32x2 cvv = w2v * xv + (w1v * v1 + (w0v * v2 + bv));
+                    const f32x2 o = gelu_tanh2(cgv) * cvv;
+                    ow[m][nj] = cvt_pk_bf16(o.x, o.y);
                     pg = xg; pv = xv; } }
 #pragma unroll
             for (int m = 0; m < 4; ++m)
@@ -335,7 +353,7 @@
     }
 };
 __device__ __forceinline__ void tr_item(const float* W, int ldw, bf16_t* WT, int Kd, int k0, int n0, int sc0, const float* kscale, const float* nscale, LAS float* scr, int lane) {
-#pragma unroll 8
+#pragma unroll
     for (int i = 0; i < 32; ++i) { const int kk = 2 * i + (lane >> 5); float v = W[(size_t)(k0 + kk) * ldw + sc0 + (lane & 31)]; if (kscale) v *= kscale[k0 + kk]; scr[kk * 33 + (lane & 31)] = v; }
     LDS_FENCE();
     const int c = lane & 7;
@@ -371,6 +389,16 @@
         const float v = j < 8 ? P.w_in[(size_t)l * 1024 * 2056 + (size_t)k * 2056 + 1536 + j] * P.mix_g[l * 1024 + k] : 0.f;
         wt[(size_t)l * WLAYER + WDT + j * 1024 + k] = f2bf(v);
     }
+    {
+        const f32x4* ps = (const f32x4*)P.p; bf16_t* pb = (bf16_t*)P.out; const int NT = G * 512; constexpr int NV = NL * T * DPLE / 4;
+        for (int idx = bid * 512 + tid; idx < NV; idx += 8 * NT) {
+            f32x4 v[8];
+#pragma unroll
+            for (int k = 0; k < 8; ++k) if (idx + k * NT < NV) v[k] = __builtin_nontemporal_load(ps + idx + k * NT);
+#pragma unroll
+            for (int k = 0; k < 8; ++k) if (idx + k * NT < NV) { u32x2 w; w.x = cvt_pk_bf16(v[k].x, v[k].y); w.y = cvt_pk_bf16(v[k].z, v[k].w); *(u32x2*)(pb + (size_t)(idx + k * NT) * 4) = w; }
+        }
+    }
     bf16_t* hb0 = (bf16_t*)(P.ws + OFF_HB0); float* ss0 = (float*)(P.ws + OFF_SS);
     for (int row = gw; row < T; row += NGW) {
         const f32x4* xr = (const f32x4*)(P.x + (size_t)row * D) + lane; float s = 0.f;
@@ -383,10 +411,11 @@
 }
 
 #define MFMA32(a, b, c) __builtin_amdgcn_mfma_f32_32x32x16_bf16((a), (b), (c), 0, 0, 0)
-__device__ __forceinline__ void conv8x2(const bf16_t* proj, long row0, int tl0, bool seqstart, int pcol, const float* cw, const float* cb, int xch, float (&o0)[8], float (&o1)[8]) {
-    unsigned v[11];
+__device__ __forceinline__ void conv_load(const bf16_t* proj, long row0, int tl0, bool seqstart, int pcol, unsigned (&v)[11]) {
 #pragma unroll
     for (int i = 0; i < 11; ++i) { const int tl = tl0 - 3 + i; v[i] = (tl >= 0 || !seqstart) ? *(const unsigned*)(proj + (size_t)(row0 + tl) * NPROJ + pcol) : 0u; }
+}
+__device__ __forceinline__ void conv_apply(const unsigned (&v)[11], const float* cw, const float* cb, int xch, float (&o0)[8], float (&o1)[8]) {
     const f32x2 w0 = *(const f32x2*)(cw + xch), w1 = *(const f32x2*)(cw + 1024 + xch), w2 = *(const f32x2*)(cw + 2048 + xch), w3 = *(const f32x2*)(cw + 3072 + xch), bb = *(const f32x2*)(cb + xch);
 #pragma unroll
     for (int i = 0; i < 8; ++i) {
@@ -439,18 +468,24 @@
         if (wave < 4 && lane == 0) C.cdecay[(size_t)(b * 128 + c) * 8 + 4 * g + wave] = __expf(last);
     }
     __syncthreads();
-    for (int idx = tid; idx < 192 * 16; idx += 512) {
-        const int cp = idx % 192, r = idx / 192; const bool isx = cp < 128;
-        const int xch = isx ? g * 256 + 2 * cp : 512 + g * 128 + 2 * (cp - 128);
-        float o0[8], o1[8];
-        conv8x2(C.proj, row0, 8 * r, c == 0, 512 + xch, C.cw, C.cb, xch, o0, o1);
-        if (isx) { const int hh = cp >> 5; const float al = acs[hh * 128 + 127];
-#pragma unroll
-            for (int i = 0; i < 8; ++i) { const float sc = dtT[hh * 128 + 8 * r + i] * __expf(al - acs[hh * 128 + 8 * r + i]); o0[i] *= sc; o1[i] *= sc; } }
-        LAS bf16_t* dst = isx ? XdT + (2 * cp) * PIT + 8 * r : BT + (2 * (cp - 128)) * PIT + 8 * r;
-        u32x4 w0, w1; w0.x = cvt_pk_bf16(o0[0], o0[1]); w0.y = cvt_pk_bf16(o0[2], o0[3]); w0.z = cvt_pk_bf16(o0[4], o0[5]); w0.w = cvt_pk_bf16(o0[6], o0[7]);
-        w1.x = cvt_pk_bf16(o1[0], o1[1]); w1.y = cvt_pk_bf16(o1[2], o1[3]); w1.z = cvt_pk_bf16(o1[4], o1[5]); w1.w = cvt_pk_bf16(o1[6], o1[7]);
-        *(LAS u32x4*)dst = w0; *(LAS u32x4*)(dst + PIT) = w1;
+#pragma unroll 1
+    for (int bt = 0; bt < 2; ++bt) {
+        unsigned v[3][11];
+#pragma unroll
+        for (int k = 0; k < 3; ++k) { const int idx = tid + 512 * (3 * bt + k), cp = idx % 192, r = idx / 192; const int xch = cp < 128 ? g * 256 + 2 * cp : 512 + g * 128 + 2 * (cp - 128);
+            conv_load(C.proj, row0, 8 * r, c == 0, 512 + xch, v[k]); }
+#pragma unroll
+        for (int k = 0; k < 3; ++k) { const int idx = tid + 512 * (3 * bt + k), cp = idx % 192, r = idx / 192; const bool isx = cp < 128;
+            const int xch = isx ? g * 256 + 2 * cp : 512 + g * 128 + 2 * (cp - 128);
+            float o0[8], o1[8];
+            conv_apply(v[k], C.cw, C.cb, xch, o0, o1);
+            if (isx) { const int hh = cp >> 5; const float al = acs[hh * 128 + 127];
+#pragma unroll
+                for (int i = 0; i < 8; ++i) { const float sc = dtT[hh * 128 + 8 * r + i] * __expf(al - acs[hh * 128 + 8 * r + i]); o0[i] *= sc; o1[i] *= sc; } }
+            LAS bf16_t* dst = isx ? XdT + (2 * cp) * PIT + 8 * r : BT + (2 * (cp - 128)) * PIT + 8 * r;
+            u32x4 w0, w1; w0.x = cvt_pk_bf16(o0[0], o0[1]); w0.y = cvt_pk_bf16(o0[2], o0[3]); w0.z = cvt_pk_bf16(o0[4], o0[5]); w0.w = cvt_pk_bf16(o0[6], o0[7]);
+            w1.x = cvt_pk_bf16(o1[0], o1[1]); w1.y = cvt_pk_bf16(o1[2], o1[3]); w1.z = cvt_pk_bf16(o1[4], o1[5]); w1.w = cvt_pk_bf16(o1[6], o1[7]);
+            *(LAS u32x4*)dst = w0; *(LAS u32x4*)(dst + PIT) = w1; }
     }
     __syncthreads();
     {
@@ -551,15 +586,23 @@
     { const int tok = tid >> 2, hh = tid & 3; dtT[hh * 128 + tok] = C.dtbuf[(size_t)(row0 + tok) * 8 + 4 * g + hh]; }
     __syncthreads();
     { const float Ah = wave < 4 ? -__expf(C.a_log[4 * g + wave]) : 0.f; (void)chunk_cumsum(dtT, acs, wave, lane, Ah); }
-    for (int idx = tid; idx < 128 * 16; idx += 512) {
-        const int cp = idx & 127, r = idx >> 7; const bool isB = cp < 64;
-        const int xch = isB ? 512 + g * 128 + 2 * cp : 768 + g * 128 + 2 * (cp - 64);
-        float o0[8], o1[8];
-        conv8x2(C.proj, row0, 8 * r, c == 0, 512 + xch, C.cw, C.cb, xch, o0, o1);
-        LAS bf16_t* dst = (isB ? Bn + 2 * cp : Cn + 2 * (cp - 64)) + (8 * r) * PIT;
-#pragma unroll
-        for (int i = 0; i < 8; ++i) *(LAS unsigned*)(dst + i * PIT) = cvt_pk_bf16(o0[i], o1[i]);
-    }
+    {
+        unsigned v[4][11];
+#pragma unroll
+        for (int k = 0; k < 4; ++k) { const int idx = tid + 512 * k, cp = idx & 127, r = idx >> 7; const int xch = cp < 64 ? 512 + g * 128 + 2 * cp : 768 + g * 128 + 2 * (cp - 64);
+            conv_load(C.proj, row0, 8 * r, c == 0, 512 + xch, v[k]); }
+#pragma unroll
+        for (int k = 0; k < 4; ++k) { const int idx = tid + 512 * k, cp = idx & 127, r = idx >> 7; const bool isB = cp < 64;
+            const int xch = isB ? 512 + g * 128 + 2 * cp : 768 + g * 128 + 2 * (cp - 64);
+            float o0[8], o1[8];
+            conv_apply(v[k], C.cw, C.cb, xch, o0, o1);
+            LAS bf16_t* dst = (isB ? Bn + 2 * cp : Cn + 2 * (cp - 64)) + (8 * r) * PIT;
+#pragma unroll
+            for (int i = 0; i < 8; ++i) *(LAS unsigned*)(dst + i * PIT) = cvt_pk_bf16(o0[i], o1[i]); }
+    }
+    unsigned vx[4][11];
+#pragma unroll
+    for (int k = 0; k < 4; ++k) { const int idx = tid + 512 * k, cp = idx & 127, r = idx >> 7; conv_load(C.proj, row0, 8 * r, c == 0, 512 + g * 256 + 2 * cp, vx[k]); }
     __syncthreads();
     {
         const int mi = wave >> 1, r = lane & 31, hq = lane >> 5;
@@ -580,15 +623,14 @@
             for (int e = 0; e < 16; ++e) { const int l = 32 * mi + (e & 3) + 8 * (e >> 2) + 4 * hq; CBm[l * PIT + 32 * ni + r] = f2bf(acc[j][e]); } }
     }
     __syncthreads();
-    for (int idx = tid; idx < 128 * 16; idx += 512) {
-        const int cp = idx & 127, r = idx >> 7; const int xch = g * 256 + 2 * cp;
+#pragma unroll
+    for (int k = 0; k < 4; ++k) { const int idx = tid + 512 * k, cp = idx & 127, r = idx >> 7; const int xch = g * 256 + 2 * cp;
         float o0[8], o1[8];
-        conv8x2(C.proj, row0, 8 * r, c == 0, 512 + xch, C.cw, C.cb, xch, o0, o1);
+        conv_apply(vx[k], C.cw, C.cb, xch, o0, o1);
         LAS bf16_t* dst = XT + (2 * cp) * PIT + 8 * r;
         u32x4 w0, w1; w0.x = cvt_pk_bf16(o0[0], o0[1]); w0.y = cvt_pk_bf16(o0[2], o0[3]); w0.z = cvt_pk_bf16(o0[4], o0[5]); w0.w = cvt_pk_bf16(o0[6], o0[7]);
         w1.x = cvt_pk_bf16(o1[0], o1[1]); w1.y = cvt_pk_bf16(o1[2], o1[3]); w1.z = cvt_pk_bf16(o1[4], o1[5]); w1.w = cvt_pk_bf16(o1[6], o1[7]);
-        *(LAS u32x4*)dst = w0; *(LAS u32x4*)(dst + PIT) = w1;
-    }
+        *(LAS u32x4*)dst = w0; *(LAS u32x4*)(dst + PIT) = w1; }
     __syncthreads();
     const int hh = wave >> 1, lh = wave & 1, r = lane & 31, hq = lane >> 5, h = 4 * g + hh;
     f32x16 acc[2][2];
@@ -600,15 +642,20 @@
             for (int e = 0; e < 16; ++e) acc[i][j][e] = 0.f;
     {
         const bf16_t* pv = C.states + ((size_t)(b * 128 + c) * 8 + h) * 64 * 128;
-#pragma unroll 2
+        bf16x8 pa[8][2];
+#pragma unroll
+        for (int ks = 0; ks < 8; ++ks)
+#pragma unroll
+            for (int i = 0; i < 2; ++i) pa[ks][i] = *(const bf16x8*)(pv + (32 * i + r) * 128 + 16 * ks + 8 * hq);
+#pragma unroll
         for (int ks = 0; ks < 8; ++ks) {
-            bf16x8 a[2], bb[2];
-#pragma unroll
-            for (int i = 0; i < 2; ++i) { a[i] = *(const bf16x8*)(pv + (32 * i + r) * 128 + 16 * ks + 8 * hq); bb[i] = *(const LAS bf16x8*)(Cn + (64 * lh + 32 * i + r) * PIT + 16 * ks + 8 * hq); }
+            bf16x8 bb[2];
+#pragma unroll
+            for (int i = 0; i < 2; ++i) bb[i] = *(const LAS bf16x8*)(Cn + (64 * lh + 32 * i + r) * PIT + 16 * ks + 8 * hq);
 #pragma unroll
             for (int i = 0; i < 2; ++i)
 #pragma unroll
-                for (int j = 0; j < 2; ++j) acc[i][j] = MFMA32(a[i], bb[j], acc[i][j]);
+                for (int j = 0; j < 2; ++j) acc[i][j] = MFMA32(pa[ks][i], bb[j], acc[i][j]);
         }
 #pragma unroll
         for (int j = 0; j < 2; ++j) { const float el = __expf(acs[hh * 128 + 64 * lh + 32 * j + r]);
@@ -667,24 +714,34 @@
     __syncthreads();
 }
 
-__device__ __forceinline__ void fixup_phase(const Params& P, int l, bf16_t* act, const float* head, const float* tail, bf16_t* pb, int G, int bid) {
+struct FixIn { f32x2 tm2[2], tm1[2], h0[2], h1[2], w0[2], w1[2], w2[2], bb[2]; };
+__device__ __forceinline__ void fix_load(const float* head, const float* tail, const float* cw, const float* cb, int s, int j, FixIn& f) {
+    const bool first = (s & 255) == 0;
+#pragma unroll
+    for (int gv = 0; gv < 2; ++gv) { const int col = j + gv * DFF; const f32x2 z = {0.f, 0.f};
+        f.tm2[gv] = first ? z : *(const f32x2*)(tail + (size_t)((s - 1) * 2) * DUP + col); f.tm1[gv] = first ? z : *(const f32x2*)(tail + (size_t)((s - 1) * 2 + 1) * DUP + col);
+        f.h0[gv] = *(const f32x2*)(head + (size_t)(s * 2) * DUP + col); f.h1[gv] = *(const f32x2*)(head + (size_t)(s * 2 + 1) * DUP + col);
+        f.w0[gv] = *(const f32x2*)(cw + col); f.w1[gv] = *(const f32x2*)(cw + DUP + col); f.w2[gv] = *(const f32x2*)(cw + 2 * DUP + col); f.bb[gv] = *(const f32x2*)(cb + col); }
+}
+__device__ __forceinline__ void fix_apply(const FixIn& f, bf16_t* act, int s, int j) {
+    f32x2 c0[2], c1[2];
+#pragma unroll
+    for (int gv = 0; gv < 2; ++gv) { c0[gv] = f.bb[gv] + f.w0[gv] * f.tm2[gv] + f.w1[gv] * f.tm1[gv] + f.w2[gv] * f.h0[gv]; c1[gv] = f.bb[gv] + f.w0[gv] * f.tm1[gv] + f.w1[gv] * f.h0[gv] + f.w2[gv] * f.h1[gv]; }
+    *(unsigned*)(act + (size_t)(64 * s) * DFF + j) = cvt_pk_bf16(gelu_tanh(c0[0].x) * c0[1].x, gelu_tanh(c0[0].y) * c0[1].y);
+    *(unsigned*)(act + (size_t)(64 * s + 1) * DFF + j) = cvt_pk_bf16(gelu_tanh(c1[0].x) * c1[1].x, gelu_tanh(c1[0].y) * c1[1].y);
+}
+__device__ __forceinline__ void fixup_phase(const Params& P, int l, bf16_t* act, const float* head, const float* tail, int G, int bid) {
     const float* cw = P.fconv_w + (size_t)l * 3 * DUP; const float* cb = P.fconv_b + (size_t)l * DUP;
     int tid_ = threadIdx.x; asm volatile("" : "+v"(tid_)); const int gt = bid * 512 + tid_, NT = G * 512;
-    for (int idx = gt; idx < 512 * DFF; idx += NT) {
-        const int s = idx / DFF, j = idx % DFF; const bool first = (s & 255) == 0;
-        float o[2];
-        float cvals[2][2];
-#pragma unroll
-        for (int gv = 0; gv < 2; ++gv) { const int col = j + gv * DFF;
-            const float tm2 = first ? 0.f : tail[(size_t)((s - 1) * 2) * DUP + col], tm1 = first ? 0.f : tail[(size_t)((s - 1) * 2 + 1) * DUP + col];
-            const float h0 = head[(size_t)(s * 2) * DUP + col], h1 = head[(size_t)(s * 2 + 1) * DUP + col];
-            const float w0 = cw[col], w1 = cw[DUP + col], w2 = cw[2 * DUP + col], bb = cb[col];
-            cvals[gv][0] = bb + w0 * tm2 + w1 * tm1 + w2 * h0; cvals[gv][1] = bb + w0 * tm1 + w1 * h0 + w2 * h1; }
-        o[0] = gelu_tanh(cvals[0][0]) * cvals[1][0]; o[1] = gelu_tanh(cvals[0][1]) * cvals[1][1];
-        act[(size_t)(64 * s) * DFF + j] = f2bf(o[0]); act[(size_t)(64 * s + 1) * DFF + j] = f2bf(o[1]);
-    }
-    const f32x4* ps = (const f32x4*)(P.p + (size_t)l * T * DPLE);
-    for (int idx = gt; idx < T * DPLE / 4; idx += NT) { const f32x4 v = ps[idx]; u32x2 w; w.x = cvt_pk_bf16(v.x, v.y); w.y = cvt_pk_bf16(v.z, v.w); *(u32x2*)(pb + (size_t)idx * 4) = w; }
+    constexpr int NI = 512 * (DFF / 2);
+    for (int idx = gt; idx < NI; idx += 2 * NT) {
+        const int i2 = idx + NT; const bool two = i2 < NI;
+        FixIn f0, f1;
+        fix_load(head, tail, cw, cb, idx / (DFF / 2), 2 * (idx % (DFF / 2)), f0);
+        if (two) fix_load(head, tail, cw, cb, i2 / (DFF / 2), 2 * (i2 % (DFF / 2)), f1);
+        fix_apply(f0, act, idx / (DFF / 2), 2 * (idx % (DFF / 2)));
+        if (two) fix_apply(f1, act, i2 / (DFF / 2), 2 * (i2 % (DFF / 2)));
+    }
 }
 
 #define XB_TMO      128
@@ -766,7 +823,8 @@
     bf16_t* wt = (bf16_t*)(P.ws + OFF_WT);
     bf16_t* proj = (bf16_t*)(P.ws + OFF_R); bf16_t* act = proj; bf16_t* states = (bf16_t*)(P.ws + OFF_ST);
     bf16_t* mix = (bf16_t*)(P.ws + OFF_MIX); bf16_t* qb = mix; float* head = (float*)(P.ws + OFF_MIX); float* tail = (float*)(P.ws + OFF_TAIL);
-    bf16_t* pb = (bf16_t*)(P.ws + OFF_PB); float* dtbuf = (float*)(P.ws + OFF_DT); float* cdecay = (float*)(P.ws + OFF_CD);
+    bf16_t* pball = (bf16_t*)P.out;
+    float* dtbuf = (float*)(P.ws + OFF_DT); float* cdecay = (float*)(P.ws + OFF_CD);
     pg8::StaticOrder S;
     volatile LAS unsigned* xst = (volatile LAS unsigned*)(lds + LDS_BYTES - 16);
     if (threadIdx.x == 0) { xst[0] = 0u; xst[1] = 0u; }
@@ -781,7 +839,8 @@
         const bf16_t* wl = wt + (size_t)l * WLAYER;
         bf16_t* hb = cur ? hbuf[1] : hbuf[0]; bf16_t* hbn = cur ? hbuf[0] : hbuf[1];
         float* ss = cur ? ssbuf[1] : ssbuf[0]; float* ssn = cur ? ssbuf[0] : ssbuf[1];
-        { S.init(T, NPROJ, G, bid); EpiIn E{proj, ss}; pg8::gemm_phase<EpiIn, pg8::StaticOrder, true, true>(lds, pg8::Gemm{hb, wl + WIN, T, NPROJ, D}, S, E); }
+        { RsOrder<false> SR; SR.init(T, NPROJ, G, bid); SR.ss = ss; SR.rsbuf = (LAS float*)(lds + 139264); SR.cw = nullptr; SR.cb = nullptr; SR.pbuf = nullptr; SR.na = 0;
+          EpiIn E{proj, (const LAS float*)(lds + 139264), 0}; pg8::gemm_phase<EpiIn, RsOrder<false>, true, true>(lds, pg8::Gemm{hb, wl + WIN, T, NPROJ, D}, SR, E); }
         xcd_barrier(xb);
         SsdCtx C{proj, hb, ss, wl + WDT, P.conv_w + (size_t)l * 4 * 1024, P.conv_b + (size_t)l * 1024, P.dt_bias + l * 8, P.a_log + l * 8, P.d_skip + l * 8, P.norm_g + l * 512,
                  states, dtbuf, cdecay, mix, wl + WPOOL};
@@ -796,13 +855,13 @@
         xcd_barrier(xb);
         { S.init(T, D, G, bid); EpiRes<false> E{hb, hb, ss, nullptr, nullptr}; pg8::gemm_phase<EpiRes<false>, pg8::StaticOrder, true, true>(lds, pg8::Gemm{mix, wl + WOUT, T, D, D}, S, E); }
         xcd_barrier(xb);
-        { UpOrder SU; SU.init(T, DUP, G, bid); SU.cw = P.fconv_w + (size_t)l * 3 * DUP; SU.cb = P.fconv_b + (size_t)l * DUP; SU.pbuf = (LAS float*)(lds + 131072); SU.na = 0;
-          EpiUp E{act, ss, (const LAS float*)(lds + 131072), head, tail, 0}; pg8::gemm_phase<EpiUp, UpOrder, true, true>(lds, pg8::Gemm{hb, wl + WUP, T, DUP, D}, SU, E); }
+        { RsOrder<true> SU; SU.init(T, DUP, G, bid); SU.ss = ss; SU.rsbuf = (LAS float*)(lds + 139264); SU.cw = P.fconv_w + (size_t)l * 3 * DUP; SU.cb = P.fconv_b + (size_t)l * DUP; SU.pbuf = (LAS float*)(lds + 131072); SU.na = 0;
+          EpiUp E{act, (const LAS float*)(lds + 139264), (const LAS float*)(lds + 131072), head, tail, 0}; pg8::gemm_phase<EpiUp, RsOrder<true>, true, true>(lds, pg8::Gemm{hb, wl + WUP, T, DUP, D}, SU, E); }
         xcd_barrier(xb);
-        fixup_phase(P, l, act, head, tail, pb, G, bid);
+        fixup_phase(P, l, act, head, tail, G, bid);
         xcd_barrier(xb);
         { S.init(T, D, G, bid); EpiRes<false> E{hb, hb, ss, nullptr, nullptr}; pg8::gemm_phase<EpiRes<false>, pg8::StaticOrder, true, true>(lds, pg8::Gemm{act, wl + WDOWN, T, D, DFF}, S, E); }
-        { S.init(T, D, G, bid); EpiQ E{qb}; pg8::gemm_phase<EpiQ, pg8::StaticOrder, true, true>(lds, pg8::Gemm{pb, wl + WPLE, T, D, DPLE}, S, E); }
+        { S.init(T, D, G, bid); EpiQ E{qb}; pg8::gemm_phase<EpiQ, pg8::StaticOrder, true, true>(lds, pg8::Gemm{pball + (size_t)l * T * DPLE, wl + WPLE, T, D, DPLE}, S, E); }
         xcd_barrier(xb);
         { S.init(T, D, G, bid); EpiRes<true> E{hb, hbn, ssn, ss, qb}; pg8::gemm_phase<EpiRes<true>, pg8::StaticOrder, true, true>(lds, pg8::Gemm{hb, wl + WGATE, T, D, D}, S, E); }
         xcd_barrier(xb);
```

Result: faster. 4.969 ms (-2.5%).
